# Kernel optimization log

Hardware: AMD Instinct MI355X
Metric: run time of the kernel (lower is better)

## Reference

```python
"""One inference step of a 1-layer hybrid streaming encoder (chunk-causal, CHUNK=64 frames).

Layer: adaLN-modulated RMSNorm -> parallel token mixers on the same normalised input
(A: HGRN2 gated linear recurrence with state expansion; B: chunked attention over own chunk
+ 8 previous chunks with a learned clipped relative-position bias), each branch projected to
D_MODEL, merged by per-channel sigmoid gates from the input, one output projection, gated residual;
then adaLN-modulated RMSNorm -> SwiGLU FFN, gated residual. Final RMSNorm.

Inputs:
  x_prompt (BATCH, SEQ, D_MODEL), x_sample (DEC_BATCH, DEC_SEQ, D_MODEL)
  c_prompt (BATCH, D_MODEL), c_sample (DEC_BATCH, D_MODEL)
  state_hgrn (DEPTH, DEC_BATCH, H_A, DK_A, DV_A)            recurrent matrix state of mixer A
  cache_k, cache_v (DEPTH, DEC_BATCH, min(WINDOW, PAST_LEN), H_B, DH_B)  newest rows of mixer B
  weights (leading DEPTH axis), norm_final (D_MODEL,)
Returns the tuple
  (y_prompt (BATCH, SEQ, D_MODEL),
   y_sample (DEC_BATCH, DEC_SEQ, D_MODEL),
   state_hgrn_prompt (DEPTH, BATCH, H_A, DK_A, DV_A),
   cache_k_prompt, cache_v_prompt (DEPTH, BATCH, min(WINDOW, SEQ), H_B, DH_B),
   state_hgrn_sample (DEPTH, DEC_BATCH, H_A, DK_A, DV_A),
   cache_k_sample, cache_v_sample (DEPTH, DEC_BATCH, DEC_SEQ, H_B, DH_B))
"""
import jax, jax.numpy as jnp
from jax import lax
import numpy as np

D_MODEL = 1024
BATCH = 2
SEQ = 16384
DEPTH = 1
DEC_BATCH = 32
DEC_SEQ = 64
PAST_LEN = 2048

CHUNK = 64
H_A = 4
DK_A = 128
DV_A = 128
K_A = H_A * DK_A
V_A = H_A * DV_A
H_B = 8
DH_B = 64
W_B = H_B * DH_B
N_PAST_CHUNKS = 8
WINDOW = N_PAST_CHUNKS * CHUNK
REL_CLIP = 128
NUM_REL = CHUNK + REL_CLIP
D_FF = -(-8 * D_MODEL // (3 * 256)) * 256
SPLIT_SIZES = [K_A, K_A, V_A, V_A, W_B, W_B, W_B, D_MODEL, D_MODEL]
IN_COLS = int(sum(SPLIT_SIZES))
EPS = 1e-6
NEG = -1e30


def rmsnorm(x, g):
    xf = x.astype(jnp.float32)
    y = xf * lax.rsqrt(jnp.mean(xf * xf, axis=-1, keepdims=True) + EPS) * g.astype(jnp.float32)
    return y.astype(x.dtype)


def hgrn2_recurrence(q, logf, k, v, s0):
    b, l = q.shape[:2]
    c = CHUNK if l % CHUNK == 0 else l
    n = l // c

    def to_chunks(t):
        return t.reshape(b, n, c, *t.shape[2:]).swapaxes(0, 1)

    tri = jnp.tril(jnp.ones((c, c), dtype=bool))

    def step(s, inp):
        qc, lfc, kc, vc = inp
        cum = jnp.cumsum(lfc, axis=1)
        tot = cum[:, -1]
        ref = cum[:, c // 2][:, None]
        a = jnp.einsum('bthk,bshk->bhts', qc * jnp.exp(cum - ref), kc * jnp.exp(ref - cum))
        a = jnp.where(tri, a, 0.0)
        o = (jnp.einsum('bhts,bshv->bthv', a, vc)
             + jnp.einsum('bthk,bhkv->bthv', qc * jnp.exp(cum), s))
        s_new = (jnp.exp(tot)[..., None] * s
                 + jnp.einsum('bshk,bshv->bhkv', kc * jnp.exp(tot[:, None] - cum), vc))
        return s_new, o

    s_fin, o = lax.scan(step, s0, (to_chunks(q), to_chunks(logf), to_chunks(k), to_chunks(v)))
    o = o.swapaxes(0, 1).reshape(b, l, *o.shape[3:])
    return o, s_fin


def band_attention(q, k, v, q_pos, k_pos, rel_bias):
    s = jnp.einsum('bqhd,bkhd->bhqk', q, k).astype(jnp.float32) * (DH_B ** -0.5)
    dist = q_pos[:, None] - k_pos[None, :]
    bias = rel_bias.astype(jnp.float32)[:, jnp.clip(dist, -(CHUNK - 1), REL_CLIP) + (CHUNK - 1)]
    qc = (q_pos // CHUNK)[:, None]
    kc = (k_pos // CHUNK)[None, :]
    mask = (k_pos[None, :] >= 0) & (kc <= qc) & (qc - kc <= N_PAST_CHUNKS)
    s = jnp.where(mask[None, None], s + bias[None], NEG)
    p = jax.nn.softmax(s, axis=-1).astype(v.dtype)
    return jnp.einsum('bhqk,bkhd->bqhd', p, v)


def prompt_band_attention(q, k, v, rel_bias):
    b, l, h, d = q.shape
    n = l // CHUNK
    pad = ((0, 0), (WINDOW, 0), (0, 0), (0, 0))
    kp = jnp.pad(k, pad)
    vp = jnp.pad(v, pad)

    def one_chunk(i):
        start = i * CHUNK
        qc = lax.dynamic_slice_in_dim(q, start, CHUNK, axis=1)
        kc = lax.dynamic_slice_in_dim(kp, start, WINDOW + CHUNK, axis=1)
        vc = lax.dynamic_slice_in_dim(vp, start, WINDOW + CHUNK, axis=1)
        q_pos = start + jnp.arange(CHUNK, dtype=jnp.int32)
        k_pos = start - WINDOW + jnp.arange(WINDOW + CHUNK, dtype=jnp.int32)
        return band_attention(qc, kc, vc, q_pos, k_pos, rel_bias)

    o = lax.map(one_chunk, jnp.arange(n, dtype=jnp.int32))
    return o.swapaxes(0, 1).reshape(b, l, h, d)


def mixer(h, lb, w_in, hgrn_out_norm, w_branch_a, rel_bias, w_branch_b, w_out, s0, kv_cache):
    b, l, _ = h.shape
    p = h @ w_in
    qa, fa, ia, ga, qb, kb, vb, gate_a, gate_b = jnp.split(
        p, list(np.cumsum(SPLIT_SIZES)[:-1]), axis=-1)
    f = lb + (1.0 - lb) * jax.nn.sigmoid(fa.astype(jnp.float32))
    logf = jnp.log(f).reshape(b, l, H_A, DK_A)
    k_a = (1.0 - f).reshape(b, l, H_A, DK_A)
    q_a = jax.nn.silu(qa.astype(jnp.float32)).reshape(b, l, H_A, DK_A)
    v_a = ia.astype(jnp.float32).reshape(b, l, H_A, DV_A)
    o_a, s_fin = hgrn2_recurrence(q_a, logf, k_a, v_a, s0.astype(jnp.float32))
    o_a = o_a * lax.rsqrt(jnp.mean(o_a * o_a, axis=-1, keepdims=True) + EPS)
    o_a = (o_a.reshape(b, l, V_A) * hgrn_out_norm.astype(jnp.float32)).astype(h.dtype)
    y_a = (o_a * jax.nn.silu(ga)) @ w_branch_a
    q_b = qb.reshape(b, l, H_B, DH_B)
    k_b = kb.reshape(b, l, H_B, DH_B)
    v_b = vb.reshape(b, l, H_B, DH_B)
    if kv_cache is None:
        o_b = prompt_band_attention(q_b, k_b, v_b, rel_bias)
        keep = min(WINDOW, l)
        k_rows, v_rows = k_b[:, l - keep:], v_b[:, l - keep:]
    else:
        ck, cv = kv_cache
        w = ck.shape[1]
        q_pos = PAST_LEN + jnp.arange(l, dtype=jnp.int32)
        k_pos = jnp.concatenate([PAST_LEN - w + jnp.arange(w, dtype=jnp.int32), q_pos])
        o_b = band_attention(q_b, jnp.concatenate([ck, k_b], axis=1),
                             jnp.concatenate([cv, v_b], axis=1), q_pos, k_pos, rel_bias)
        k_rows, v_rows = k_b, v_b
    y_b = o_b.reshape(b, l, W_B) @ w_branch_b
    y = (jax.nn.sigmoid(gate_a) * y_a + jax.nn.sigmoid(gate_b) * y_b) @ w_out
    return y, s_fin.astype(h.dtype), k_rows, v_rows


def trunk(x, c, states, caches_k, caches_v, w_ada, b_ada, norm_mix, w_in, hgrn_lb_logits,
          hgrn_out_norm, w_branch_a, rel_bias, w_branch_b, w_out, norm_ffn, w_ffn_in,
          w_ffn_out, norm_final):
    b = x.shape[0]
    lb_all = jnp.cumsum(jax.nn.softmax(hgrn_lb_logits.astype(jnp.float32), axis=0), axis=0)
    new_s, new_k, new_v = [], [], []
    for layer in range(DEPTH):
        mod = jax.nn.silu(c) @ w_ada[layer] + b_ada[layer]
        sh1, sc1, g1, sh2, sc2, g2 = jnp.split(mod[:, None, :], 6, axis=-1)
        h = rmsnorm(x, norm_mix[layer]) * (1.0 + sc1) + sh1
        if states is None:
            s0 = jnp.zeros((b, H_A, DK_A, DV_A), jnp.float32)
            kv = None
        else:
            s0 = states[layer]
            kv = (caches_k[layer], caches_v[layer])
        y, s_fin, k_rows, v_rows = mixer(h, lb_all[layer], w_in[layer], hgrn_out_norm[layer],
                                         w_branch_a[layer], rel_bias[layer], w_branch_b[layer],
                                         w_out[layer], s0, kv)
        x = x + g1 * y
        h = rmsnorm(x, norm_ffn[layer]) * (1.0 + sc2) + sh2
        a, u = jnp.split(h @ w_ffn_in[layer], 2, axis=-1)
        x = x + g2 * ((jax.nn.silu(a) * u) @ w_ffn_out[layer])
        new_s.append(s_fin)
        new_k.append(k_rows)
        new_v.append(v_rows)
    return rmsnorm(x, norm_final), jnp.stack(new_s), jnp.stack(new_k), jnp.stack(new_v)


def setup_inputs(seed: int = 0) -> dict:
    key = jax.random.key(seed)
    ks = jax.random.split(key, 24)
    f32 = jnp.float32

    def nrm(k, shape, scale=1.0):
        return jax.random.normal(k, shape, f32) * scale

    cache_rows = min(WINDOW, PAST_LEN)
    return {
        'x_prompt': nrm(ks[0], (BATCH, SEQ, D_MODEL)),
        'x_sample': nrm(ks[1], (DEC_BATCH, DEC_SEQ, D_MODEL)),
        'c_prompt': nrm(ks[2], (BATCH, D_MODEL)),
        'c_sample': nrm(ks[3], (DEC_BATCH, D_MODEL)),
        'state_hgrn': nrm(ks[4], (DEPTH, DEC_BATCH, H_A, DK_A, DV_A), 0.5),
        'cache_k': nrm(ks[5], (DEPTH, DEC_BATCH, cache_rows, H_B, DH_B)),
        'cache_v': nrm(ks[6], (DEPTH, DEC_BATCH, cache_rows, H_B, DH_B)),
        'w_ada': nrm(ks[7], (DEPTH, D_MODEL, 6 * D_MODEL), 0.5 * D_MODEL ** -0.5),
        'b_ada': nrm(ks[8], (DEPTH, 6 * D_MODEL), 0.02),
        'norm_mix': 1.0 + nrm(ks[9], (DEPTH, D_MODEL), 0.05),
        'w_in': nrm(ks[10], (DEPTH, D_MODEL, IN_COLS), D_MODEL ** -0.5),
        'hgrn_lb_logits': nrm(ks[11], (DEPTH + 1, K_A), 0.1),
        'hgrn_out_norm': 1.0 + nrm(ks[12], (DEPTH, V_A), 0.05),
        'w_branch_a': nrm(ks[13], (DEPTH, V_A, D_MODEL), V_A ** -0.5),
        'rel_bias': nrm(ks[14], (DEPTH, H_B, NUM_REL), 0.5),
        'w_branch_b': nrm(ks[15], (DEPTH, W_B, D_MODEL), W_B ** -0.5),
        'w_out': nrm(ks[16], (DEPTH, D_MODEL, D_MODEL), D_MODEL ** -0.5),
        'norm_ffn': 1.0 + nrm(ks[17], (DEPTH, D_MODEL), 0.05),
        'w_ffn_in': nrm(ks[18], (DEPTH, D_MODEL, 2 * D_FF), D_MODEL ** -0.5),
        'w_ffn_out': nrm(ks[19], (DEPTH, D_FF, D_MODEL), D_FF ** -0.5),
        'norm_final': 1.0 + nrm(ks[20], (D_MODEL,), 0.05),
    }


def reference(x_prompt, x_sample, c_prompt, c_sample, state_hgrn, cache_k, cache_v, w_ada, b_ada,
              norm_mix, w_in, hgrn_lb_logits, hgrn_out_norm, w_branch_a, rel_bias, w_branch_b,
              w_out, norm_ffn, w_ffn_in, w_ffn_out, norm_final):
    y_prompt, s_p, k_p, v_p = trunk(x_prompt, c_prompt, None, None, None, w_ada, b_ada, norm_mix,
                                    w_in, hgrn_lb_logits, hgrn_out_norm, w_branch_a, rel_bias,
                                    w_branch_b, w_out, norm_ffn, w_ffn_in, w_ffn_out, norm_final)
    y_sample, s_s, k_s, v_s = trunk(x_sample, c_sample, state_hgrn, cache_k, cache_v, w_ada, b_ada,
                                    norm_mix, w_in, hgrn_lb_logits, hgrn_out_norm, w_branch_a,
                                    rel_bias, w_branch_b, w_out, norm_ffn, w_ffn_in, w_ffn_out,
                                    norm_final)
    return (y_prompt, y_sample, s_p, k_p, v_p, s_s, k_s, v_s)
```

## Files before the change

### kernel.hip

```cpp
#include <hip/hip_runtime.h>
#include <hip/hip_cooperative_groups.h>
#include <cstdio>
#include <cstdint>
namespace cg = cooperative_groups;
#ifndef PROBE_DUP
#define PROBE_DUP 0
#endif

#define DI __device__ __forceinline__
#define LAS __attribute__((address_space(3)))
typedef unsigned short bf16_t;
typedef short bf16x8 __attribute__((ext_vector_type(8)));
typedef float f32x4 __attribute__((ext_vector_type(4)));
typedef float f32x2 __attribute__((ext_vector_type(2)));
typedef float f32x16 __attribute__((ext_vector_type(16)));
typedef unsigned u32x4 __attribute__((ext_vector_type(4)));
typedef unsigned u32x2 __attribute__((ext_vector_type(2)));
typedef __bf16 bf2_t __attribute__((ext_vector_type(2)));

constexpr int D = 1024, TP = 32768, TS = 2048, T = TP + TS, NCH = T / 64, NBATCH = 34;
constexpr int INC = 5632, FF = 2816;
constexpr float EPS = 1e-6f, LOG2E = 1.4426950408889634f;
constexpr size_t OFF_Y = 0, OFF_SP = (size_t)T * D, OFF_KP = OFF_SP + 131072, OFF_VP = OFF_KP + 524288, OFF_SS = OFF_VP + 524288,
                 OFF_KS = OFF_SS + 2097152, OFF_VS = OFF_KS + 1048576, OUT_TOTAL = OFF_VS + 1048576;
constexpr size_t MiB = 1u << 20;
constexpr size_t WS_MOD = 1 * MiB, WS_DEC = 2 * MiB, WS_SC = 4 * MiB, WS_WADA = 5 * MiB, WS_WIN = 17 * MiB, WS_WAB = 28 * MiB, WS_WO = 30 * MiB,
                 WS_WFI = 32 * MiB, WS_WFO = 43 * MiB, WS_H = 50 * MiB, WS_QOB = 118 * MiB, WS_KA = 186 * MiB, WS_VA = 220 * MiB, WS_GA = 254 * MiB,
                 WS_KB = 288 * MiB, WS_VB = 322 * MiB, WS_CUM = 356 * MiB, WS_SST = 424 * MiB, WS_END = 492 * MiB;
constexpr size_t WS_U = WS_H, WS_M = WS_KA, WS_HID = WS_QOB;
constexpr size_t WS_BAR = 0, BAR_BYTES = 16384;
constexpr int LDS_BYTES = 140 * 1024, LDS_ST_OFF = 136 * 1024;

struct Params {
    const float *x_prompt, *x_sample, *c_prompt, *c_sample, *state, *cache_k, *cache_v, *w_ada, *b_ada, *norm_mix, *w_in, *lb_logits, *out_norm,
                *w_a, *rel_bias, *w_b, *w_out, *norm_ffn, *w_ffn_in, *w_ffn_out, *norm_final;
    float* out; unsigned char* ws;
};

DI int fresh_tid() { int t = threadIdx.x; asm volatile("" : "+v"(t)); return t; }
DI int launder(int v) { asm volatile("" : "+v"(v)); return v; }
DI unsigned pk2(float a, float b) { f32x2 v = {a, b}; bf2_t r = __builtin_convertvector(v, bf2_t); return __builtin_bit_cast(unsigned, r); }
DI float bflo(unsigned u) { return __uint_as_float(u << 16); }
DI float bfhi(unsigned u) { return __uint_as_float(u & 0xffff0000u); }
DI float bf2f(short s) { return __uint_as_float(((unsigned)(unsigned short)s) << 16); }
DI float sigm(float x) { return __builtin_amdgcn_rcpf(1.f + __expf(-x)); }
DI float silu(float x) { return x * sigm(x); }
DI int batch_of(int r) { return r < TP ? (r >> 14) : 2 + ((r - TP) >> 6); }
DI int crow(int reg, int h) { return (reg & 3) + 8 * (reg >> 2) + 4 * h; }
DI bf16x8 pack8(const f32x16& x, int s) {
    u32x4 p; p.x = pk2(x[8 * s], x[8 * s + 1]); p.y = pk2(x[8 * s + 2], x[8 * s + 3]); p.z = pk2(x[8 * s + 4], x[8 * s + 5]); p.w = pk2(x[8 * s + 6], x[8 * s + 7]);
    return __builtin_bit_cast(bf16x8, p);
}
DI bf16x8 pack8f(const float* v) { u32x4 p; p.x = pk2(v[0], v[1]); p.y = pk2(v[2], v[3]); p.z = pk2(v[4], v[5]); p.w = pk2(v[6], v[7]); return __builtin_bit_cast(bf16x8, p); }
DI bf16x8 ident_frag(int ks, int l31, int hf) {
    const int jj = l31 - 16 * ks - 8 * hf; bf16x8 r;
#pragma unroll
    for (int j = 0; j < 8; ++j) r[j] = (j == jj) ? (short)0x3F80 : (short)0;
    return r;
}
#define MFMA32(a, b, c) __builtin_amdgcn_mfma_f32_32x32x16_bf16((a), (b), (c), 0, 0, 0)
DI f32x16 zero16() { f32x16 z;
#pragma unroll
    for (int i = 0; i < 16; ++i) z[i] = 0.f; return z; }

namespace pg8 {
constexpr int BM = 256, BK = 64, HALF = 128, HTB = HALF * BK * 2, STAGE_BYTES = 8 * HTB, NXCD = 8, WGM = 8;
__host__ __device__ __forceinline__ int lds_byte(int r, int c) { const int st = (r >> 4) * 2 + (c >> 5), rr = r & 15, cc = c & 31, ob = rr * 64 + cc * 2; return st * 1024 + (ob ^ (((ob >> 9) & 1) << 5)); }
__host__ __device__ __forceinline__ void stage_rc(int b, int& R, int& C) { const int st = b / 1024, sb = b % 1024, swz = sb ^ (((sb >> 9) & 1) << 5); R = (st >> 1) * 16 + swz / 64; C = (st & 1) * 32 + (swz % 64) / 2; }
__host__ __device__ __forceinline__ int perm32(int rho) { const int n = rho >> 4, i = rho & 15; return 8 * (i >> 2) + 4 * n + (i & 3); }
struct Unit { int pm, pn; };
struct Gemm { const bf16_t* A; const bf16_t* Bt; int M, N, K; };
struct StaticOrder {
    int nM, nN, nwg, G, c;
    __device__ void init(int M, int N, int G_, int c_) { nM = M / BM; nN = N / BM; nwg = nM * nN; G = G_; c = c_; }
    __device__ bool next(int i, Unit& u) const {
        const long L = (long)i * G + c; if (L >= nwg) return false;
        int wgid = (int)L; { const int q = nwg / NXCD, r = nwg % NXCD, xcd = wgid % NXCD, off = wgid / NXCD; wgid = (xcd < r ? xcd * (q + 1) : r * (q + 1) + (xcd - r) * q) + off; }
        const int nig = WGM * nN, gid = wgid / nig, fm = gid * WGM, gsz = (nM - fm) < WGM ? (nM - fm) : WGM;
        u.pm = fm + ((wgid % nig) % gsz); u.pn = (wgid % nig) / gsz; return true;
    }
};
template <class Epi, class Sched, bool ALIGN_EPI = false, bool SP2 = false>
__device__ __forceinline__ void gemm_phase(LAS unsigned char* lds, const Gemm g, const Sched& S, const Epi& E) {
    const int tid = fresh_tid(), wid = __builtin_amdgcn_readfirstlane(tid >> 6), lane = tid & 63, wr = wid >> 2, wc = wid & 3, fr = lane & 15, fq = lane >> 4;
    const int K = g.K, nt = K / BK;
    unsigned voffA[2], voffB[2];
#pragma unroll
    for (int i = 0; i < 2; ++i) { int R, C; stage_rc(tid * 16 + i * 8192, R, C); const int Rb = Epi::PERM ? ((R & ~31) + perm32(R & 31)) : R;
        voffA[i] = (unsigned)(R * K + C) * 2u; voffB[i] = (unsigned)(Rb * K + C) * 2u; }
    const size_t kstep = (size_t)(BK * 2);
    const size_t hstep = (size_t)HALF * K * 2;
    const size_t tstep = 2 * hstep;
    const unsigned ldsw = (unsigned)wid * 1024u;
    const int aoff = lds_byte(wr * 64 + fr, fq * 8), boff = lds_byte(wc * 32 + fr, fq * 8);
#define PG8_SA(b, h) (((b) * 2 + (h)) * HTB)
#define PG8_SB(b, h) ((4 + (b) * 2 + (h)) * HTB)
#define PG8_STAGE(bufoff, gbase, voff) do { _Pragma("unroll") for (int _i = 0; _i < 2; ++_i) \
        __builtin_amdgcn_global_load_lds((const unsigned*)((const char*)(gbase) + (voff)[_i]), (LAS unsigned*)(lds + (bufoff) + ldsw + _i * 8192), 16, 0, 0); } while (0)
#define PG8_LDA(dst, b, h) do { _Pragma("unroll") for (int m = 0; m < 4; ++m) _Pragma("unroll") for (int k = 0; k < 2; ++k) dst[m][k] = *(const LAS bf16x8*)(lds + PG8_SA(b, h) + aoff + m * 2048 + k * 1024); } while (0)
#define PG8_LDB(dst, b, h) do { _Pragma("unroll") for (int n = 0; n < 2; ++n) _Pragma("unroll") for (int k = 0; k < 2; ++k) dst[n][k] = *(const LAS bf16x8*)(lds + PG8_SB(b, h) + boff + n * 2048 + k * 1024); } while (0)
#define PG8_MMA(ai, bj, At, Bt) do { __builtin_amdgcn_s_setprio(1); _Pragma("unroll") for (int m = 0; m < 4; ++m) _Pragma("unroll") for (int n = 0; n < 2; ++n) _Pragma("unroll") for (int k = 0; k < 2; ++k) \
        acc[ai][bj][m][n] = __builtin_amdgcn_mfma_f32_16x16x32_bf16(Bt[n][k], At[m][k], acc[ai][bj][m][n], 0, 0, 0); __builtin_amdgcn_s_setprio(0); } while (0)
#define PG8_WAIT_V(n) asm volatile("s_waitcnt vmcnt(" #n ")" ::: "memory")
#define PG8_WAIT_L(n) asm volatile("s_waitcnt lgkmcnt(" #n ")" ::: "memory")
#define PG8_BAR __builtin_amdgcn_s_barrier()
#define PG8_SCHED __builtin_amdgcn_sched_barrier(0)
    Unit cur, nxt; int ui = 0;
    if (!S.next(0, cur)) return;
    f32x4 acc[2][2][4][2];
#pragma unroll
    for (int a = 0; a < 2; ++a)
#pragma unroll
        for (int b = 0; b < 2; ++b)
#pragma unroll
            for (int m = 0; m < 4; ++m)
#pragma unroll
                for (int n = 0; n < 2; ++n) acc[a][b][m][n] = (f32x4){0.f, 0.f, 0.f, 0.f};
    bf16x8 At[4][2], B0[2][2], B1[2][2];
    const char* cA = (const char*)g.A + (size_t)cur.pm * tstep; const char* cB = (const char*)g.Bt + (size_t)cur.pn * tstep;
    if constexpr (SP2) {
        PG8_STAGE(PG8_SB(0, 0), cB, voffB); PG8_STAGE(PG8_SB(0, 1), cB + hstep, voffB); PG8_STAGE(PG8_SA(0, 0), cA, voffA); PG8_STAGE(PG8_SA(0, 1), cA + hstep, voffA);
        if (wr == 1) PG8_BAR;
        PG8_WAIT_V(2); PG8_BAR;
        PG8_STAGE(PG8_SB(1, 0), cB + kstep, voffB); PG8_STAGE(PG8_SA(1, 0), cA + kstep, voffA); PG8_STAGE(PG8_SB(1, 1), cB + hstep + kstep, voffB);
        PG8_WAIT_V(6); PG8_BAR;
    } else {
        PG8_STAGE(PG8_SB(0, 0), cB, voffB); PG8_STAGE(PG8_SA(0, 0), cA, voffA); PG8_STAGE(PG8_SB(0, 1), cB + hstep, voffB); PG8_STAGE(PG8_SA(0, 1), cA + hstep, voffA);
        if (wr == 1) PG8_BAR;
        PG8_WAIT_V(4); PG8_BAR;
        PG8_STAGE(PG8_SB(1, 0), cB + kstep, voffB); PG8_STAGE(PG8_SA(1, 0), cA + kstep, voffA); PG8_STAGE(PG8_SB(1, 1), cB + hstep + kstep, voffB);
        PG8_WAIT_V(6); PG8_BAR;
    }
    for (;;) {
        const bool has_next = S.next(ui + 1, nxt);
        const char* nA = has_next ? (const char*)g.A + (size_t)nxt.pm * tstep : cA; const char* nB = has_next ? (const char*)g.Bt + (size_t)nxt.pn * tstep : cB;
        for (int t = 0; t < nt; t += 2) {
            if constexpr (Epi::MIDK) { if (t == nt / 2) E.mid(acc, cur, wr, wc, fr, fq); }
            const bool last = (t == nt - 2);
            const char* a1 = cA + (size_t)(t + 1) * kstep;
            const char* a2 = last ? nA : cA + (size_t)(t + 2) * kstep; const char* b2 = last ? nB : cB + (size_t)(t + 2) * kstep;
            const char* a3 = a2 + kstep; const char* b3 = b2 + kstep;
            if constexpr (SP2) {
            PG8_LDB(B0, 0, 0); PG8_LDB(B1, 0, 1); PG8_SCHED; PG8_LDA(At, 0, 0); PG8_STAGE(PG8_SA(1, 1), a1 + hstep, voffA);
            PG8_WAIT_V(8); PG8_WAIT_L(0); PG8_BAR; PG8_MMA(0, 0, At, B0); PG8_MMA(0, 1, At, B1); PG8_BAR; PG8_SCHED;
            PG8_LDA(At, 0, 1); PG8_STAGE(PG8_SB(0, 0), b2, voffB); PG8_STAGE(PG8_SB(0, 1), b2 + hstep, voffB); PG8_STAGE(PG8_SA(0, 0), a2, voffA);
            PG8_WAIT_V(8); PG8_WAIT_L(0); PG8_BAR; PG8_MMA(1, 0, At, B0); PG8_MMA(1, 1, At, B1); PG8_BAR; PG8_SCHED;
            PG8_LDB(B0, 1, 0); PG8_LDB(B1, 1, 1); PG8_SCHED; PG8_LDA(At, 1, 0); PG8_STAGE(PG8_SA(0, 1), a2 + hstep, voffA);
            PG8_WAIT_V(8); PG8_WAIT_L(0); PG8_BAR; PG8_MMA(0, 0, At, B0); PG8_MMA(0, 1, At, B1); PG8_BAR; PG8_SCHED;
            PG8_LDA(At, 1, 1); PG8_STAGE(PG8_SB(1, 0), b3, voffB); PG8_STAGE(PG8_SB(1, 1), b3 + hstep, voffB); PG8_STAGE(PG8_SA(1, 0), a3, voffA);
            PG8_WAIT_V(8); PG8_WAIT_L(0); PG8_BAR; PG8_MMA(1, 0, At, B0); PG8_MMA(1, 1, At, B1); PG8_BAR; PG8_SCHED;
            } else {
            PG8_LDB(B0, 0, 0); PG8_SCHED; PG8_LDA(At, 0, 0); PG8_STAGE(PG8_SA(1, 1), a1 + hstep, voffA);
            PG8_WAIT_L(8); PG8_BAR; PG8_WAIT_L(0); PG8_MMA(0, 0, At, B0); PG8_BAR; PG8_SCHED;
            PG8_LDB(B1, 0, 1); PG8_STAGE(PG8_SB(0, 0), b2, voffB);
            PG8_BAR; PG8_WAIT_L(0); PG8_MMA(0, 1, At, B1); PG8_BAR;
            PG8_LDA(At, 0, 1); PG8_STAGE(PG8_SA(0, 0), a2, voffA);
            PG8_BAR; PG8_WAIT_L(0); PG8_MMA(1, 0, At, B0); PG8_BAR; PG8_SCHED;
            PG8_STAGE(PG8_SB(0, 1), b2 + hstep, voffB);
            PG8_WAIT_V(6); PG8_BAR; PG8_MMA(1, 1, At, B1); PG8_BAR;
            PG8_LDB(B0, 1, 0); PG8_SCHED; PG8_LDA(At, 1, 0); PG8_STAGE(PG8_SA(0, 1), a2 + hstep, voffA);
            PG8_WAIT_L(8); PG8_BAR; PG8_WAIT_L(0); PG8_MMA(0, 0, At, B0); PG8_BAR; PG8_SCHED;
            PG8_LDB(B1, 1, 1); PG8_STAGE(PG8_SB(1, 0), b3, voffB);
            PG8_BAR; PG8_WAIT_L(0); PG8_MMA(0, 1, At, B1); PG8_BAR;
            PG8_LDA(At, 1, 1); PG8_STAGE(PG8_SA(1, 0), a3, voffA);
            PG8_BAR; PG8_WAIT_L(0); PG8_MMA(1, 0, At, B0); PG8_BAR; PG8_SCHED;
            PG8_STAGE(PG8_SB(1, 1), b3 + hstep, voffB);
            PG8_WAIT_V(6); PG8_BAR; PG8_MMA(1, 1, At, B1); PG8_BAR;
            }
        }
        if constexpr (ALIGN_EPI) { if (wr == 0) PG8_BAR; }
        E(acc, cur, wr, wc, fr, fq);
        if (!has_next) break;
#pragma unroll
        for (int a = 0; a < 2; ++a)
#pragma unroll
            for (int b = 0; b < 2; ++b)
#pragma unroll
                for (int m = 0; m < 4; ++m)
#pragma unroll
                    for (int n = 0; n < 2; ++n) acc[a][b][m][n] = (f32x4){0.f, 0.f, 0.f, 0.f};
        cur = nxt; cA = nA; cB = nB; ++ui;
        if constexpr (ALIGN_EPI) { if (wr == 1) PG8_BAR; }
    }
    PG8_WAIT_V(0);
    if constexpr (!ALIGN_EPI) { if (wr == 0) PG8_BAR; }
    PG8_BAR;
#undef PG8_SA
#undef PG8_SB
#undef PG8_STAGE
#undef PG8_LDA
#undef PG8_LDB
#undef PG8_MMA
#undef PG8_WAIT_V
#undef PG8_WAIT_L
#undef PG8_BAR
#undef PG8_SCHED
}
}
using pg8::Unit;
typedef f32x4 Acc[2][2][4][2];

DI u32x4 pack_row8(const f32x4& v0, const f32x4& v1) { u32x4 w; w.x = pk2(v0[0], v0[1]); w.y = pk2(v0[2], v0[3]); w.z = pk2(v1[0], v1[1]); w.w = pk2(v1[2], v1[3]); return w; }

struct EpiMod {
    static constexpr bool PERM = false, MIDK = false;
    float* mod; const float* bias;
    DI void operator()(Acc& acc, const Unit& u, int wr, int wc, int fr, int fq) const {
        { const int t_ = fresh_tid(); fr = t_ & 15; fq = (t_ >> 4) & 3; }
        if (u.pm != 0 || wr != 0) return;
#pragma unroll
        for (int m = 0; m < 3; ++m) { const int r = 16 * m + fr; if (r < NBATCH) {
#pragma unroll
            for (int bj = 0; bj < 2; ++bj)
#pragma unroll
                for (int n = 0; n < 2; ++n) { const int col = u.pn * 256 + bj * 128 + wc * 32 + n * 16 + 4 * fq;
                    *(f32x4*)(mod + (size_t)r * 6144 + col) = acc[0][bj][m][n] + *(const f32x4*)(bias + col); } } }
    }
};

struct EpiIn {
    static constexpr bool PERM = true, MIDK = false;
    bf16_t *QOB, *KA, *VA, *GA, *KB, *VB, *SGA, *SGB; float *CUM, *DEC; const float* lbl; float* out;
    DI void operator()(Acc& acc, const Unit& u, int wr, int wc, int fr, int fq) const {
        { const int t_ = fresh_tid(); fr = t_ & 15; fq = (t_ >> 4) & 3; }
        const int pn = u.pn, rt = wr * 64 + fr, row0 = u.pm * 256 + rt, cw = wc * 32 + 8 * fq, lane = fq * 16 + fr;
        if (pn >= 14) {
            const size_t o0 = (size_t)row0 * 1024 + (pn - 14) * 128 + cw;
#pragma unroll
            for (int ai = 0; ai < 2; ++ai)
#pragma unroll
                for (int m = 0; m < 4; ++m) { f32x4 r0, r1, b0, b1;
#pragma unroll
                    for (int j = 0; j < 4; ++j) { b0[j] = sigm(acc[ai][1][m][0][j]); b1[j] = sigm(acc[ai][1][m][1][j]);
                        r0[j] = sigm(acc[ai][0][m][0][j]) * __builtin_amdgcn_rcpf(b0[j]); r1[j] = sigm(acc[ai][0][m][1][j]) * __builtin_amdgcn_rcpf(b1[j]); }
                    const size_t o = o0 + (size_t)(ai * 128 + m * 16) * 1024;
                    *(u32x4*)(SGA + o) = pack_row8(r0, r1); *(u32x4*)(SGB + o) = pack_row8(b0, b1); __builtin_amdgcn_sched_barrier(0); }
            return;
        }
        const int seg = pn >> 1, col0 = (pn & 1) * 256 + cw;
        if (seg == 1) {
#pragma unroll
            for (int bj = 0; bj < 2; ++bj) {
                float lb[2][4];
#pragma unroll
                for (int n = 0; n < 2; ++n)
#pragma unroll
                    for (int j = 0; j < 4; ++j) { const int c = col0 + bj * 128 + 4 * n + j; lb[n][j] = __builtin_amdgcn_rcpf(1.f + __expf(lbl[512 + c] - lbl[c])); }
#pragma unroll
                for (int ai = 0; ai < 2; ++ai) {
                    const size_t rbase = (size_t)(u.pm * 256 + ai * 128 + wr * 64 + launder(fr)) * 512 + col0 + bj * 128;
#pragma unroll
                    for (int m = 0; m < 4; ++m) { f32x4 k0, k1;
#pragma unroll
                        for (int j = 0; j < 4; ++j) {
                            float f = lb[0][j] + (1.f - lb[0][j]) * sigm(acc[ai][bj][m][0][j]); k0[j] = 1.f - f; acc[ai][bj][m][0][j] = __logf(f);
                            f = lb[1][j] + (1.f - lb[1][j]) * sigm(acc[ai][bj][m][1][j]); k1[j] = 1.f - f; acc[ai][bj][m][1][j] = __logf(f); }
                        *(u32x4*)(KA + rbase + (size_t)m * 16 * 512) = pack_row8(k0, k1); }
                    __builtin_amdgcn_sched_barrier(0);
#pragma unroll
                    for (int n = 0; n < 2; ++n)
#pragma unroll
                        for (int j = 0; j < 4; ++j) { float carry = 0.f;
#pragma unroll
                            for (int m = 0; m < 4; ++m) { float v = acc[ai][bj][m][n][j];
                                v += __int_as_float(__builtin_amdgcn_update_dpp(0, __float_as_int(v), 0x111, 0xf, 0xf, false));
                                v += __int_as_float(__builtin_amdgcn_update_dpp(0, __float_as_int(v), 0x112, 0xf, 0xf, false));
                                v += __int_as_float(__builtin_amdgcn_update_dpp(0, __float_as_int(v), 0x114, 0xf, 0xf, false));
                                v += __int_as_float(__builtin_amdgcn_update_dpp(0, __float_as_int(v), 0x118, 0xf, 0xf, false));
                                v += carry; carry = __shfl(v, lane | 15); acc[ai][bj][m][n][j] = v; } }
                    __builtin_amdgcn_sched_barrier(0);
#pragma unroll
                    for (int m = 0; m < 4; ++m) { float* cp = CUM + rbase + (size_t)m * 16 * 512; *(f32x4*)cp = acc[ai][bj][m][0]; *(f32x4*)(cp + 4) = acc[ai][bj][m][1]; }
                    if (fr == 15) {
#pragma unroll
                        for (int n = 0; n < 2; ++n) { f32x4 e;
#pragma unroll
                            for (int j = 0; j < 4; ++j) e[j] = __expf(acc[ai][bj][3][n][j]);
                            *(f32x4*)(DEC + (size_t)(u.pm * 4 + ai * 2 + wr) * 512 + col0 + bj * 128 + 4 * n) = e; } }
                    __builtin_amdgcn_sched_barrier(0);
                }
            }
            return;
        }
        bf16_t* dst; int pitch = 512; float* o32 = nullptr;
        switch (seg) {
            case 0: dst = QOB + col0; pitch = 1024; break;
            case 2: dst = VA + col0; break;
            case 3: dst = GA + col0; break;
            case 4: dst = QOB + 512 + col0; pitch = 1024; break;
            case 5: dst = KB + col0; break;
            default: dst = VB + col0; break;
        }
        if (seg >= 5) {
            if (u.pm >= 128) o32 = out + (seg == 5 ? OFF_KS : OFF_VS) + (size_t)((u.pm - 128) * 256 + rt) * 512 + col0;
            else if ((u.pm & 63) >= 62) o32 = out + (seg == 5 ? OFF_KP : OFF_VP) + (size_t)((u.pm >> 6) * 512 + ((u.pm & 63) - 62) * 256 + rt) * 512 + col0;
        }
        const bool act = (seg == 0 || seg == 3);
#pragma unroll
        for (int ai = 0; ai < 2; ++ai)
#pragma unroll
            for (int m = 0; m < 4; ++m)
#pragma unroll
                for (int bj = 0; bj < 2; ++bj) { f32x4 v0 = acc[ai][bj][m][0], v1 = acc[ai][bj][m][1];
                    if (act) {
#pragma unroll
                        for (int j = 0; j < 4; ++j) { v0[j] = silu(v0[j]); v1[j] = silu(v1[j]); } }
                    *(u32x4*)(dst + (size_t)(row0 + ai * 128 + m * 16) * pitch + bj * 128) = pack_row8(v0, v1);
                    if (o32) { float* op = o32 + (size_t)(ai * 128 + m * 16) * 512 + bj * 128; *(f32x4*)op = v0; *(f32x4*)(op + 4) = v1; } __builtin_amdgcn_sched_barrier(0); }
    }
};

struct EpiMerge {
    static constexpr bool PERM = true, MIDK = true;
    const bf16_t *SGR, *SGB; bf16_t* Mo;
    DI void mid(Acc& acc, const Unit& u, int wr, int wc, int fr, int fq) const {
        { const int t_ = fresh_tid(); fr = t_ & 15; fq = (t_ >> 4) & 3; }
        const size_t base = (size_t)(u.pm * 256 + wr * 64 + fr) * 1024 + u.pn * 256 + wc * 32 + 8 * fq;
#pragma unroll
        for (int ai = 0; ai < 2; ++ai) { u32x4 a[4][2];
#pragma unroll
            for (int m = 0; m < 4; ++m)
#pragma unroll
                for (int bj = 0; bj < 2; ++bj) a[m][bj] = *(const u32x4*)(SGR + base + (size_t)(ai * 128 + m * 16) * 1024 + bj * 128);
#pragma unroll
            for (int m = 0; m < 4; ++m)
#pragma unroll
                for (int bj = 0; bj < 2; ++bj)
#pragma unroll
                    for (int j = 0; j < 4; ++j) { acc[ai][bj][m][j >> 1][(j & 1) * 2] *= bflo(a[m][bj][j]); acc[ai][bj][m][j >> 1][(j & 1) * 2 + 1] *= bfhi(a[m][bj][j]); }
            __builtin_amdgcn_sched_barrier(0); }
    }
    DI void operator()(Acc& acc, const Unit& u, int wr, int wc, int fr, int fq) const {
        { const int t_ = fresh_tid(); fr = t_ & 15; fq = (t_ >> 4) & 3; }
        const size_t base = (size_t)(u.pm * 256 + wr * 64 + fr) * 1024 + u.pn * 256 + wc * 32 + 8 * fq;
#pragma unroll
        for (int ai = 0; ai < 2; ++ai) { u32x4 b[4][2];
#pragma unroll
            for (int m = 0; m < 4; ++m)
#pragma unroll
                for (int bj = 0; bj < 2; ++bj) b[m][bj] = *(const u32x4*)(SGB + base + (size_t)(ai * 128 + m * 16) * 1024 + bj * 128);
#pragma unroll
            for (int m = 0; m < 4; ++m)
#pragma unroll
                for (int bj = 0; bj < 2; ++bj) { f32x4 v0 = acc[ai][bj][m][0], v1 = acc[ai][bj][m][1]; const u32x4 g = b[m][bj];
                    v0[0] *= bflo(g[0]); v0[1] *= bfhi(g[0]); v0[2] *= bflo(g[1]); v0[3] *= bfhi(g[1]);
                    v1[0] *= bflo(g[2]); v1[1] *= bfhi(g[2]); v1[2] *= bflo(g[3]); v1[3] *= bfhi(g[3]);
                    *(u32x4*)(Mo + base + (size_t)(ai * 128 + m * 16) * 1024 + bj * 128) = pack_row8(v0, v1); }
            __builtin_amdgcn_sched_barrier(0); }
    }
};

struct EpiRes {
    static constexpr bool PERM = false, MIDK = false;
    const float *xp, *xs; float* out; const float* gmod;
    DI void operator()(Acc& acc, const Unit& u, int wr, int wc, int fr, int fq) const {
        { const int t_ = fresh_tid(); fr = t_ & 15; fq = (t_ >> 4) & 3; }
        const int colb = u.pn * 256 + wc * 32 + 4 * fq;
#pragma unroll
        for (int ai = 0; ai < 2; ++ai) { const int r0 = u.pm * 256 + ai * 128 + wr * 64 + fr;
            const float* g = gmod + (size_t)batch_of(r0) * 6144 + colb; const float* xr = (r0 < TP ? xp + (size_t)r0 * D : xs + (size_t)(r0 - TP) * D) + colb; float* orow = out + (size_t)r0 * D + colb;
            f32x4 gv[2][2], xv[4][2][2];
#pragma unroll
            for (int bj = 0; bj < 2; ++bj)
#pragma unroll
                for (int n = 0; n < 2; ++n) gv[bj][n] = *(const f32x4*)(g + bj * 128 + n * 16);
#pragma unroll
            for (int m = 0; m < 4; ++m)
#pragma unroll
                for (int bj = 0; bj < 2; ++bj)
#pragma unroll
                    for (int n = 0; n < 2; ++n) xv[m][bj][n] = *(const f32x4*)(xr + (size_t)m * 16 * D + bj * 128 + n * 16);
#pragma unroll
            for (int m = 0; m < 4; ++m)
#pragma unroll
                for (int bj = 0; bj < 2; ++bj)
#pragma unroll
                    for (int n = 0; n < 2; ++n) *(f32x4*)(orow + (size_t)m * 16 * D + bj * 128 + n * 16) = xv[m][bj][n] + gv[bj][n] * acc[ai][bj][m][n];
            __builtin_amdgcn_sched_barrier(0); }
    }
};

struct EpiFfnIn {
    static constexpr bool PERM = true, MIDK = false;
    bf16_t* HID;
    DI void operator()(Acc& acc, const Unit& u, int wr, int wc, int fr, int fq) const {
        { const int t_ = fresh_tid(); fr = t_ & 15; fq = (t_ >> 4) & 3; }
        bf16_t* base = HID + (size_t)(u.pm * 256 + wr * 64 + fr) * FF + u.pn * 128 + wc * 32 + 8 * fq;
#pragma unroll
        for (int ai = 0; ai < 2; ++ai)
#pragma unroll
            for (int m = 0; m < 4; ++m) { f32x4 v0, v1;
#pragma unroll
                for (int j = 0; j < 4; ++j) { v0[j] = silu(acc[ai][0][m][0][j]) * acc[ai][1][m][0][j]; v1[j] = silu(acc[ai][0][m][1][j]) * acc[ai][1][m][1][j]; }
                *(u32x4*)(base + (size_t)(ai * 128 + m * 16) * FF) = pack_row8(v0, v1); __builtin_amdgcn_sched_barrier(0); }
    }
};

DI void transpose_item(const float* W, int N, bf16_t* WT, int pitch, int koff, int k0, int n0, int drow0, LAS float* scr, int lane) {
#pragma unroll 8
    for (int i = 0; i < 32; ++i) { const int kk = 2 * i + (lane >> 5); scr[kk * 33 + (lane & 31)] = W[(size_t)(k0 + kk) * N + n0 + (lane & 31)]; }
    asm volatile("s_waitcnt lgkmcnt(0)" ::: "memory");
    const int c = lane & 7;
#pragma unroll
    for (int j = 0; j < 4; ++j) { const int n = (lane >> 3) + 8 * j; const LAS float* s = scr + (8 * c) * 33 + n;
        u32x4 o; o.x = pk2(s[0 * 33], s[1 * 33]); o.y = pk2(s[2 * 33], s[3 * 33]); o.z = pk2(s[4 * 33], s[5 * 33]); o.w = pk2(s[6 * 33], s[7 * 33]);
        *(u32x4*)(WT + (size_t)(drow0 + n) * pitch + koff + k0 + 8 * c) = o; }
    asm volatile("s_waitcnt lgkmcnt(0)" ::: "memory");
}
DI void phase_prep(const Params& p, LAS unsigned char* lds) {
    const int tid = fresh_tid(), lane = tid & 63, wave = __builtin_amdgcn_readfirstlane(tid >> 6);
    LAS float* scr = (LAS float*)(lds + wave * 16384);
    const int gw = blockIdx.x * 8 + wave, NGW = gridDim.x * 8;
    unsigned char* ws = p.ws;
    constexpr int I_ADA = 16 * 192, I_IN = 16 * 176, I_A = 8 * 32, I_O = 16 * 32, I_FI = 16 * 176, I_FO = 44 * 32;
    constexpr int NIT = I_ADA + I_IN + 2 * I_A + I_O + I_FI + I_FO;
    for (int it = gw; it < NIT; it += NGW) {
        int r = it;
        if (r < I_ADA) { const int kb = r / 192, nb = r % 192; transpose_item(p.w_ada, 6144, (bf16_t*)(ws + WS_WADA), 1024, 0, 64 * kb, 32 * nb, 32 * nb, scr, lane); continue; } r -= I_ADA;
        if (r < I_IN) { const int kb = r / 176, nb = r % 176, n0 = 32 * nb; int dr = n0;
            if (n0 >= 3584) { const int j = n0 < 4608 ? n0 - 3584 : n0 - 4608; dr = 3584 + 256 * (j >> 7) + (j & 127) + (n0 < 4608 ? 0 : 128); }
            transpose_item(p.w_in, INC, (bf16_t*)(ws + WS_WIN), 1024, 0, 64 * kb, n0, dr, scr, lane); continue; } r -= I_IN;
        if (r < I_A) { const int kb = r / 32, nb = r % 32; transpose_item(p.w_a, 1024, (bf16_t*)(ws + WS_WAB), 1024, 0, 64 * kb, 32 * nb, 32 * nb, scr, lane); continue; } r -= I_A;
        if (r < I_A) { const int kb = r / 32, nb = r % 32; transpose_item(p.w_b, 1024, (bf16_t*)(ws + WS_WAB), 1024, 512, 64 * kb, 32 * nb, 32 * nb, scr, lane); continue; } r -= I_A;
        if (r < I_O) { const int kb = r / 32, nb = r % 32; transpose_item(p.w_out, 1024, (bf16_t*)(ws + WS_WO), 1024, 0, 64 * kb, 32 * nb, 32 * nb, scr, lane); continue; } r -= I_O;
        if (r < I_FI) { const int kb = r / 176, nb = r % 176; const int n0 = 32 * nb; const int j0 = n0 < FF ? n0 : n0 - FF;
            transpose_item(p.w_ffn_in, INC, (bf16_t*)(ws + WS_WFI), 1024, 0, 64 * kb, n0, 256 * (j0 >> 7) + (j0 & 127) + (n0 < FF ? 0 : 128), scr, lane); continue; } r -= I_FI;
        { const int kb = r / 32, nb = r % 32; transpose_item(p.w_ffn_out, 1024, (bf16_t*)(ws + WS_WFO), FF, 0, 64 * kb, 32 * nb, 32 * nb, scr, lane); }
    }
    bf16_t* SC = (bf16_t*)(ws + WS_SC);
    for (int i = blockIdx.x * 512 + tid; i < 256 * 1024 / 2; i += gridDim.x * 512) { const int row = (2 * i) >> 10, col = (2 * i) & 1023; float a = 0.f, b = 0.f;
        if (row < NBATCH) { const float* c = row < 2 ? p.c_prompt + row * D : p.c_sample + (row - 2) * D; a = silu(c[col]); b = silu(c[col + 1]); }
        ((unsigned*)SC)[i] = pk2(a, b); }
}

DI float wave_sum(float v) {
#pragma unroll
    for (int o = 1; o < 64; o <<= 1) v += __shfl_xor(v, o);
    return v;
}
DI void phase_norm_mod(const float* xp, const float* xs, const float* nw, const float* mod, int sh_off, int sc_off, bf16_t* H) {
    const int tid = fresh_tid(), lane = tid & 63, wave = __builtin_amdgcn_readfirstlane(tid >> 6);
    const int gw = blockIdx.x * 8 + wave, NGW = gridDim.x * 8;
    for (int r = gw; r < T; r += NGW) {
        const float* xr = r < TP ? xp + (size_t)r * D : xs + (size_t)(r - TP) * D; const float* mb = mod + (size_t)batch_of(r) * 6144;
        f32x4 v[4]; float s = 0.f;
#pragma unroll
        for (int j = 0; j < 4; ++j) { v[j] = *(const f32x4*)(xr + 4 * lane + 256 * j); s += (v[j][0] * v[j][0] + v[j][1] * v[j][1]) + (v[j][2] * v[j][2] + v[j][3] * v[j][3]); }
        const float rstd = __builtin_amdgcn_rsqf(wave_sum(s) * (1.f / D) + EPS);
#pragma unroll
        for (int j = 0; j < 4; ++j) { const int col = 4 * lane + 256 * j; const f32x4 w = *(const f32x4*)(nw + col), sc = *(const f32x4*)(mb + sc_off + col), sh = *(const f32x4*)(mb + sh_off + col);
            const f32x4 h = v[j] * rstd * w * (sc + 1.f) + sh; u32x2 o; o.x = pk2(h[0], h[1]); o.y = pk2(h[2], h[3]);
            *(u32x2*)(H + (size_t)r * D + col) = o; }
    }
}
DI void phase_final_norm(float* y, const float* nw) {
    const int tid = fresh_tid(), lane = tid & 63, wave = __builtin_amdgcn_readfirstlane(tid >> 6);
    const int gw = blockIdx.x * 8 + wave, NGW = gridDim.x * 8;
    for (int r = gw; r < T; r += NGW) { float* yr = y + (size_t)r * D;
        f32x4 v[4]; float s = 0.f;
#pragma unroll
        for (int j = 0; j < 4; ++j) { v[j] = *(const f32x4*)(yr + 4 * lane + 256 * j); s += (v[j][0] * v[j][0] + v[j][1] * v[j][1]) + (v[j][2] * v[j][2] + v[j][3] * v[j][3]); }
        const float rstd = __builtin_amdgcn_rsqf(wave_sum(s) * (1.f / D) + EPS);
#pragma unroll
        for (int j = 0; j < 4; ++j) { const int col = 4 * lane + 256 * j; *(f32x4*)(yr + col) = v[j] * rstd * *(const f32x4*)(nw + col); }
    }
}

DI void hgrn_u_item(const Params& p, int item, int lane) {
    const int c = item >> 5, rem = item & 31, h = rem >> 3, kt = (rem >> 1) & 3, vh = rem & 1, l31 = lane & 31, hf = lane >> 5;
    const float* CUM = (const float*)(p.ws + WS_CUM); const bf16_t* KA = (const bf16_t*)(p.ws + WS_KA); const bf16_t* VA = (const bf16_t*)(p.ws + WS_VA); bf16_t* U = (bf16_t*)(p.ws + WS_U);
    const int kcol = h * 128 + 32 * kt + l31;
    const float tot = CUM[(size_t)(c * 64 + 63) * 512 + kcol];
    bf16x8 kdf[2][2];
#pragma unroll
    for (int st = 0; st < 2; ++st) { f32x16 kd;
#pragma unroll
        for (int r = 0; r < 16; ++r) { const size_t idx = (size_t)(c * 64 + 32 * st + crow(r, hf)) * 512 + kcol; kd[r] = bf2f((short)KA[idx]) * __expf(tot - CUM[idx]); }
        kdf[st][0] = pack8(kd, 0); kdf[st][1] = pack8(kd, 1); }
    const bf16x8 id0 = ident_frag(0, l31, hf), id1 = ident_frag(1, l31, hf);
#pragma unroll
    for (int vtl = 0; vtl < 2; ++vtl) { const int vt = 2 * vh + vtl; f32x16 dacc = zero16();
#pragma unroll
        for (int st = 0; st < 2; ++st) { const bf16_t* vp = VA + (size_t)(c * 64 + 32 * st + l31) * 512 + h * 128 + 32 * vt + 8 * hf;
            f32x16 vx = zero16(); vx = MFMA32(*(const bf16x8*)vp, id0, vx); vx = MFMA32(*(const bf16x8*)(vp + 16), id1, vx);
            dacc = MFMA32(kdf[st][0], pack8(vx, 0), dacc); dacc = MFMA32(kdf[st][1], pack8(vx, 1), dacc); }
        bf16_t* up = U + ((size_t)(c * 4 + h) * 128 + 32 * vt + l31) * 128 + 32 * kt + 4 * hf;
#pragma unroll
        for (int g = 0; g < 4; ++g) { u32x2 o; o.x = pk2(dacc[4 * g], dacc[4 * g + 1]); o.y = pk2(dacc[4 * g + 2], dacc[4 * g + 3]); *(u32x2*)(up + 8 * g) = o; }
    }
}

DI void scan_prompt_item(const Params& p, int item, int lane) {
    const int bh = item >> 6, vp = item & 63, b = bh >> 2, h = bh & 3, kg = lane & 31, v0 = 2 * vp + (lane >> 5);
    const float* __restrict__ DEC = (const float*)(p.ws + WS_DEC) + (size_t)b * 256 * 512 + h * 128 + 4 * kg;
    const bf16_t* __restrict__ U = (const bf16_t*)(p.ws + WS_U) + ((size_t)(b * 256 * 4 + h) * 128 + v0) * 128 + 4 * kg;
    bf16_t* __restrict__ SST = (bf16_t*)(p.ws + WS_SST) + ((size_t)(b * 256 * 4 + h) * 128 + v0) * 128 + 4 * kg;
    f32x4 S0 = {0.f, 0.f, 0.f, 0.f};
    for (int n0 = 0; n0 < 256; n0 += 32) {
        f32x4 d[32]; u32x2 u[32];
#pragma unroll
        for (int i = 0; i < 32; ++i) { d[i] = *(const f32x4*)(DEC + (size_t)(n0 + i) * 512); u[i] = *(const u32x2*)(U + (size_t)(n0 + i) * 4 * 128 * 128); }
#pragma unroll
        for (int i = 0; i < 32; ++i) { u32x2 s; s.x = pk2(S0[0], S0[1]); s.y = pk2(S0[2], S0[3]); *(u32x2*)(SST + (size_t)(n0 + i) * 4 * 128 * 128) = s;
            S0[0] = d[i][0] * S0[0] + bflo(u[i].x); S0[1] = d[i][1] * S0[1] + bfhi(u[i].x); S0[2] = d[i][2] * S0[2] + bflo(u[i].y); S0[3] = d[i][3] * S0[3] + bfhi(u[i].y); }
    }
    float* sp = p.out + OFF_SP + ((size_t)bh * 128 + 4 * kg) * 128;
#pragma unroll
    for (int i = 0; i < 4; ++i) sp[(size_t)i * 128 + v0] = S0[i];
}
DI void scan_sample_item(const Params& p, int item, int lane) {
    const int bh = item >> 5, vq = item & 31, bs = bh >> 2, h = bh & 3, kg = lane & 31, vv = lane >> 5, c = 512 + bs;
    const float* DEC = (const float*)(p.ws + WS_DEC); const bf16_t* U = (const bf16_t*)(p.ws + WS_U); bf16_t* SST = (bf16_t*)(p.ws + WS_SST);
    const f32x4 d = *(const f32x4*)(DEC + (size_t)c * 512 + h * 128 + 4 * kg);
    const float* s0 = p.state + ((size_t)bh * 128 + 4 * kg) * 128; float* so = p.out + OFF_SS + ((size_t)bh * 128 + 4 * kg) * 128;
#pragma unroll
    for (int e = 0; e < 2; ++e) { const int v = 4 * vq + 2 * e + vv; const size_t o = ((size_t)(c * 4 + h) * 128 + v) * 128 + 4 * kg;
        const u32x2 u = *(const u32x2*)(U + o); f32x4 S;
#pragma unroll
        for (int i = 0; i < 4; ++i) S[i] = s0[(size_t)i * 128 + v];
        u32x2 s; s.x = pk2(S[0], S[1]); s.y = pk2(S[2], S[3]); *(u32x2*)(SST + o) = s;
        so[v] = d[0] * S[0] + bflo(u.x); so[128 + v] = d[1] * S[1] + bfhi(u.x); so[256 + v] = d[2] * S[2] + bflo(u.y); so[384 + v] = d[3] * S[3] + bfhi(u.y); }
}

constexpr size_t WS_CKB = 492 * MiB, WS_CVB = 5 * MiB;
DI void attn_item(const Params& p, int item, int lane, const LAS float* biasl, bf16_t* obase = nullptr, int opitch = 1024) {
    const int c = item >> 4, h = (item >> 1) & 7, qh = item & 1, l31 = lane & 31, hf = lane >> 5;
    bf16_t* qptr = (bf16_t*)(p.ws + WS_QOB) + (size_t)(c * 64 + qh * 32 + l31) * 1024 + 512 + h * 64;
    const bf16_t* KB = (const bf16_t*)(p.ws + WS_KB); const bf16_t* VB = (const bf16_t*)(p.ws + WS_VB);
    bf16x8 qf[4];
#pragma unroll
    for (int ks = 0; ks < 4; ++ks) qf[ks] = *(const bf16x8*)(qptr + 16 * ks + 8 * hf);
    const bf16x8 id0 = ident_frag(0, l31, hf), id1 = ident_frag(1, l31, hf);
    const LAS float* bl = biasl + h * 192;
    f32x16 OT0 = zero16(), OT1 = zero16(); float mrun = -1e30f, lsum = 0.f;
    int nchunk, db0; size_t own_first; const bf16_t *ck = KB, *cv = VB; int ncache = 0;
    if (c < 512) { const int n = c & 255, j0 = n < 8 ? n : 8; nchunk = j0 + 1; db0 = 64 * j0 + 32 * qh; own_first = (size_t)(c - j0) * 64; }
    else { nchunk = 9; ncache = 8; db0 = 512 + 32 * qh; own_first = (size_t)c * 64 - 512; ck = (const bf16_t*)(p.ws + WS_CKB) + (size_t)(c - 512) * 512 * 512 - own_first * 512; cv = (const bf16_t*)(p.ws + WS_CVB) + (size_t)(c - 512) * 512 * 512 - own_first * 512; }
    const size_t lo = (size_t)l31 * 512 + h * 64 + 8 * hf;
    u32x4 nk[2][4], nv[2][4];
#define ATT_LOAD(jj_) do { const size_t ro_ = (own_first + 64 * (jj_)) * 512 + lo; const bf16_t* kb_ = ((jj_) < ncache ? ck : KB) + ro_; const bf16_t* vb_ = ((jj_) < ncache ? cv : VB) + ro_; \
        _Pragma("unroll") for (int t = 0; t < 2; ++t) _Pragma("unroll") for (int ks = 0; ks < 4; ++ks) { nk[t][ks] = *(const u32x4*)(kb_ + t * 32 * 512 + 16 * ks); nv[t][ks] = *(const u32x4*)(vb_ + t * 32 * 512 + 16 * ks); } } while (0)
    ATT_LOAD(0);
    for (int jj = 0; jj < nchunk; ++jj) {
        bf16x8 kf[2][4], vf[2][4];
#pragma unroll
        for (int t = 0; t < 2; ++t)
#pragma unroll
            for (int ks = 0; ks < 4; ++ks) { kf[t][ks] = __builtin_bit_cast(bf16x8, nk[t][ks]); vf[t][ks] = __builtin_bit_cast(bf16x8, nv[t][ks]); }
        if (jj + 1 < nchunk) ATT_LOAD(jj + 1);
        f32x16 sa = zero16(), sb = zero16();
#pragma unroll
        for (int ks = 0; ks < 4; ++ks) { sa = MFMA32(kf[0][ks], qf[ks], sa); sb = MFMA32(kf[1][ks], qf[ks], sb); }
        const int dmin = db0 - 64 * jj - 63; float mt = -1e30f;
        if (dmin >= 128) { const float bc = bl[191];
#pragma unroll
            for (int r = 0; r < 16; ++r) { sa[r] = sa[r] * (0.125f * LOG2E) + bc; sb[r] = sb[r] * (0.125f * LOG2E) + bc; mt = fmaxf(mt, fmaxf(sa[r], sb[r])); }
        } else { const int dbase = db0 - 64 * jj + l31;
#pragma unroll
            for (int r = 0; r < 16; ++r) { int d0 = dbase - crow(r, hf), d1 = d0 - 32; d0 = d0 > 128 ? 128 : d0; d1 = d1 > 128 ? 128 : d1;
                sa[r] = sa[r] * (0.125f * LOG2E) + bl[d0 + 63]; sb[r] = sb[r] * (0.125f * LOG2E) + bl[d1 + 63]; mt = fmaxf(mt, fmaxf(sa[r], sb[r])); }
        }
        mt = fmaxf(mt, __shfl_xor(mt, 32));
        const float mnew = fmaxf(mrun, mt), alpha = __builtin_amdgcn_exp2f(mrun - mnew); mrun = mnew;
        float ps = 0.f;
#pragma unroll
        for (int r = 0; r < 16; ++r) { sa[r] = __builtin_amdgcn_exp2f(sa[r] - mnew); sb[r] = __builtin_amdgcn_exp2f(sb[r] - mnew); ps += sa[r] + sb[r]; }
        lsum = lsum * alpha + ps;
#pragma unroll
        for (int r = 0; r < 16; ++r) { OT0[r] *= alpha; OT1[r] *= alpha; }
        const bf16x8 pa0 = pack8(sa, 0), pa1 = pack8(sa, 1), pb0 = pack8(sb, 0), pb1 = pack8(sb, 1);
        f32x16 va0 = zero16(), va1 = zero16(), vb0 = zero16(), vb1 = zero16();
        va0 = MFMA32(vf[0][0], id0, va0); vb0 = MFMA32(vf[1][0], id0, vb0); va1 = MFMA32(vf[0][2], id0, va1); vb1 = MFMA32(vf[1][2], id0, vb1);
        va0 = MFMA32(vf[0][1], id1, va0); vb0 = MFMA32(vf[1][1], id1, vb0); va1 = MFMA32(vf[0][3], id1, va1); vb1 = MFMA32(vf[1][3], id1, vb1);
        OT0 = MFMA32(pack8(va0, 0), pa0, OT0); OT1 = MFMA32(pack8(va1, 0), pa0, OT1);
        OT0 = MFMA32(pack8(va0, 1), pa1, OT0); OT1 = MFMA32(pack8(va1, 1), pa1, OT1);
        OT0 = MFMA32(pack8(vb0, 0), pb0, OT0); OT1 = MFMA32(pack8(vb1, 0), pb0, OT1);
        OT0 = MFMA32(pack8(vb0, 1), pb1, OT0); OT1 = MFMA32(pack8(vb1, 1), pb1, OT1);
    }
#undef ATT_LOAD
    lsum += __shfl_xor(lsum, 32); const float inv = 1.f / lsum;
    if (obase) qptr = obase + (size_t)(c * 64 + qh * 32 + l31) * opitch + h * 64;
#pragma unroll
    for (int g = 0; g < 4; ++g) { u32x2 o; o.x = pk2(OT0[4 * g] * inv, OT0[4 * g + 1] * inv); o.y = pk2(OT0[4 * g + 2] * inv, OT0[4 * g + 3] * inv); *(u32x2*)(qptr + 8 * g + 4 * hf) = o;
        o.x = pk2(OT1[4 * g] * inv, OT1[4 * g + 1] * inv); o.y = pk2(OT1[4 * g + 2] * inv, OT1[4 * g + 3] * inv); *(u32x2*)(qptr + 32 + 8 * g + 4 * hf) = o; }
}

DI void hgrn_out_item(const Params& p, int item, int lane, bf16_t* obase = nullptr) {
    const int c = item >> 3, h = (item >> 1) & 3, tt = item & 1, l31 = lane & 31, hf = lane >> 5;
    const float* CUM = (const float*)(p.ws + WS_CUM); const bf16_t* KA = (const bf16_t*)(p.ws + WS_KA); const bf16_t* VA = (const bf16_t*)(p.ws + WS_VA);
    const bf16_t* GA = (const bf16_t*)(p.ws + WS_GA); const bf16_t* SST = (const bf16_t*)(p.ws + WS_SST);
    const int trow = c * 64 + 32 * tt + l31;
    bf16_t* qap = (bf16_t*)(p.ws + WS_QOB) + (size_t)trow * 1024 + h * 128;
    const float* cumt = CUM + (size_t)trow * 512 + h * 128; const float* refp = CUM + (size_t)(c * 64 + 32) * 512 + h * 128;
    bf16x8 qd1[8], qd2[8];
#pragma unroll
    for (int ks = 0; ks < 8; ++ks) { const int k0 = 16 * ks + 8 * hf; const bf16x8 q8 = *(const bf16x8*)(qap + k0);
        const f32x4 c0 = *(const f32x4*)(cumt + k0), c1 = *(const f32x4*)(cumt + k0 + 4), r0 = *(const f32x4*)(refp + k0), r1 = *(const f32x4*)(refp + k0 + 4);
        float a[8], b[8];
#pragma unroll
        for (int j = 0; j < 8; ++j) { const float q = bf2f(q8[j]), cu = j < 4 ? c0[j & 3] : c1[j & 3], rf = j < 4 ? r0[j & 3] : r1[j & 3]; a[j] = q * __expf(cu - rf); b[j] = q * __expf(cu); }
        qd1[ks] = pack8f(a); qd2[ks] = pack8f(b); }
    f32x16 OT[4];
#pragma unroll
    for (int vt = 0; vt < 4; ++vt) OT[vt] = zero16();
    const bf16_t* sp = SST + ((size_t)(c * 4 + h) * 128 + l31) * 128 + 8 * hf;
#pragma unroll
    for (int vt = 0; vt < 4; ++vt)
#pragma unroll
        for (int ks = 0; ks < 8; ++ks) OT[vt] = MFMA32(*(const bf16x8*)(sp + (size_t)vt * 32 * 128 + 16 * ks), qd2[ks], OT[vt]);
    const bf16x8 id0 = ident_frag(0, l31, hf), id1 = ident_frag(1, l31, hf);
    for (int st = 0; st <= tt; ++st) {
        const int srow = c * 64 + 32 * st + l31; const bf16_t* kap = KA + (size_t)srow * 512 + h * 128; const float* cums = CUM + (size_t)srow * 512 + h * 128;
        f32x16 X = zero16();
#pragma unroll
        for (int ks = 0; ks < 8; ++ks) { const int k0 = 16 * ks + 8 * hf; const bf16x8 k8 = *(const bf16x8*)(kap + k0);
            const f32x4 c0 = *(const f32x4*)(cums + k0), c1 = *(const f32x4*)(cums + k0 + 4), r0 = *(const f32x4*)(refp + k0), r1 = *(const f32x4*)(refp + k0 + 4);
            float a[8];
#pragma unroll
            for (int j = 0; j < 8; ++j) { const float cu = j < 4 ? c0[j & 3] : c1[j & 3], rf = j < 4 ? r0[j & 3] : r1[j & 3]; a[j] = bf2f(k8[j]) * __expf(rf - cu); }
            X = MFMA32(pack8f(a), qd1[ks], X); }
        if (st == tt) {
#pragma unroll
            for (int r = 0; r < 16; ++r) if (crow(r, hf) > l31) X[r] = 0.f; }
        const bf16x8 xf0 = pack8(X, 0), xf1 = pack8(X, 1);
        const bf16_t* vp = VA + (size_t)srow * 512 + h * 128 + 8 * hf;
#pragma unroll
        for (int vt = 0; vt < 4; ++vt) { f32x16 vx = zero16(); vx = MFMA32(*(const bf16x8*)(vp + 32 * vt), id0, vx); vx = MFMA32(*(const bf16x8*)(vp + 32 * vt + 16), id1, vx);
            OT[vt] = MFMA32(pack8(vx, 0), xf0, OT[vt]); OT[vt] = MFMA32(pack8(vx, 1), xf1, OT[vt]); }
    }
    float ss = 0.f;
#pragma unroll
    for (int vt = 0; vt < 4; ++vt)
#pragma unroll
        for (int r = 0; r < 16; ++r) ss += OT[vt][r] * OT[vt][r];
    ss += __shfl_xor(ss, 32);
    const float rstd = __builtin_amdgcn_rsqf(ss * (1.f / 128.f) + EPS);
    const bf16_t* gap = GA + (size_t)trow * 512 + h * 128; const float* onp = p.out_norm + h * 128;
    if (obase) qap = obase + (size_t)trow * 512 + h * 128;
#pragma unroll
    for (int vt = 0; vt < 4; ++vt)
#pragma unroll
        for (int g = 0; g < 4; ++g) { const int v0 = 32 * vt + 8 * g + 4 * hf; const f32x4 on = *(const f32x4*)(onp + v0); const u32x2 ga = *(const u32x2*)(gap + v0);
            u32x2 o; o.x = pk2(OT[vt][4 * g] * rstd * on[0] * bflo(ga.x), OT[vt][4 * g + 1] * rstd * on[1] * bfhi(ga.x));
            o.y = pk2(OT[vt][4 * g + 2] * rstd * on[2] * bflo(ga.y), OT[vt][4 * g + 3] * rstd * on[3] * bfhi(ga.y)); *(u32x2*)(qap + v0) = o; }
}


#define XB_TMO      128
#define XB_XCNT(j)  (256  + 64 * (j))
#define XB_XSUB(j)  (1280 + 64 * (j))
#define XB_XGEN(j)  (2304 + 64 * (j))
#define XB_TOP      3328
#define XB_TOPGEN   3392
#define XCD_BAR_WORDS 3456
#define XB_SPIN_CAP (1u << 18)
DI unsigned xb_ld(unsigned* p)              { return __hip_atomic_load(p, __ATOMIC_RELAXED, __HIP_MEMORY_SCOPE_AGENT); }
DI unsigned xb_add(unsigned* p, unsigned v) { return __hip_atomic_fetch_add(p, v, __ATOMIC_RELAXED, __HIP_MEMORY_SCOPE_AGENT); }
DI unsigned xb_xcc_id() { return (unsigned)__builtin_amdgcn_s_getreg((3 << 11) | 20) & 0xFu; }
#define XB_SPIN(cond, bar) do { unsigned _sp = 0; while (cond) { __builtin_amdgcn_s_sleep(1); \
    if ((++_sp & 255u) == 0u) { if (xb_ld(&(bar)[XB_TMO])) break; if (_sp > XB_SPIN_CAP) { atomicAdd(&(bar)[XB_TMO], 1u); break; } } } } while (0)
struct XcdBarrier { unsigned* bar; unsigned x; volatile LAS unsigned* st; };
DI XcdBarrier xcd_barrier_post(unsigned* bar, volatile LAS unsigned* st) {
    XcdBarrier b; b.bar = bar; b.x = xb_xcc_id(); b.st = st;
    if (threadIdx.x == 0) (void)xb_add(&bar[XB_XCNT(b.x)], 1u);
    return b;
}
DI void xcd_barrier_complete(unsigned* bar, unsigned x, unsigned& nloc, unsigned& nx) {
    const unsigned G = gridDim.x * gridDim.y * gridDim.z;
    unsigned sum, cnt, mine, sp = 0u;
    for (;;) {
        sum = 0u; cnt = 0u; mine = 0u;
#pragma unroll
        for (unsigned j = 0; j < 16; ++j) { const unsigned c = xb_ld(&bar[XB_XCNT(j)]); sum += c; cnt += (c > 0u) ? 1u : 0u; mine = (j == x) ? c : mine; }
        if (sum == G) break;
        __builtin_amdgcn_s_sleep(1);
        if ((++sp & 255u) == 0u) { if (xb_ld(&bar[XB_TMO])) break; if (sp > XB_SPIN_CAP) { atomicAdd(&bar[XB_TMO], 1u); break; } }
    }
    nloc = mine > 0u ? mine : 1u; nx = cnt > 0u ? cnt : 1u;
}
DI void xcd_barrier(const XcdBarrier& b) {
    asm volatile("s_waitcnt vmcnt(0)" ::: "memory");
    __syncthreads();
    if (threadIdx.x == 0) {
        unsigned* bar = b.bar;
        __builtin_amdgcn_s_waitcnt(0);
        unsigned nloc = b.st[0], nx = b.st[1];
        if (nloc == 0u) { xcd_barrier_complete(bar, b.x, nloc, nx); b.st[0] = nloc; b.st[1] = nx; }
        const unsigned old = xb_add(&bar[XB_XSUB(b.x)], 1u);
        const unsigned gen = old / nloc;
        if (old + 1u == (gen + 1u) * nloc) {
            __builtin_amdgcn_fence(__ATOMIC_RELEASE, "agent");
            asm volatile("s_waitcnt vmcnt(0)" ::: "memory");
            const unsigned og = xb_add(&bar[XB_TOP], 1u);
            const unsigned tg = og / nx;
            if (og + 1u == (tg + 1u) * nx) xb_add(&bar[XB_TOPGEN], 1u);
            else XB_SPIN(xb_ld(&bar[XB_TOPGEN]) == tg, bar);
            __builtin_amdgcn_fence(__ATOMIC_ACQUIRE, "agent");
            xb_add(&bar[XB_XGEN(b.x)], 1u);
            asm volatile("s_waitcnt vmcnt(0)" ::: "memory");
        } else {
            XB_SPIN(xb_ld(&bar[XB_XGEN(b.x)]) == gen, bar);
            __builtin_amdgcn_fence(__ATOMIC_ACQUIRE, "agent");
            asm volatile("s_waitcnt vmcnt(0)" ::: "memory");
        }
    }
    __syncthreads();
}

__global__ void __launch_bounds__(512, 2) fwd_megakernel(Params p) {
    extern __shared__ __attribute__((aligned(16))) unsigned char lds_raw[];
    LAS unsigned char* lds = (LAS unsigned char*)lds_raw;
    cg::grid_group grid = cg::this_grid();
    const int G = gridDim.x, bx = blockIdx.x;
    volatile LAS unsigned* bst = (volatile LAS unsigned*)(lds + LDS_ST_OFF);
    if (threadIdx.x < 2) bst[threadIdx.x] = 0u;
    __syncthreads();
    const XcdBarrier xbar = xcd_barrier_post((unsigned*)(p.ws + WS_BAR), bst);
#define GRID_BAR() xcd_barrier(xbar)
    unsigned char* ws = p.ws;
    float* MOD = (float*)(ws + WS_MOD); bf16_t* H = (bf16_t*)(ws + WS_H);

    phase_prep(p, lds);
    grid.sync();
    { pg8::Gemm g{(const bf16_t*)(ws + WS_SC), (const bf16_t*)(ws + WS_WADA), 256, 6144, 1024}; pg8::StaticOrder S; S.init(256, 6144, G, bx);
      EpiMod E{MOD, p.b_ada}; pg8::gemm_phase<EpiMod, pg8::StaticOrder, true, true>(lds, g, S, E); }
    GRID_BAR();
    phase_norm_mod(p.x_prompt, p.x_sample, p.norm_mix, MOD, 0, 1024, H);
#if PROBE_DUP == 1
    GRID_BAR(); phase_norm_mod(p.x_prompt, p.x_sample, p.norm_mix, MOD, 0, 1024, H);
#endif
#if PROBE_DUP == 10
    GRID_BAR(); GRID_BAR(); GRID_BAR(); GRID_BAR(); GRID_BAR(); GRID_BAR(); GRID_BAR(); GRID_BAR(); GRID_BAR(); GRID_BAR();
#endif
    GRID_BAR();
    { pg8::Gemm g{H, (const bf16_t*)(ws + WS_WIN), T, INC, 1024}; pg8::StaticOrder S; S.init(T, INC, G, bx);
      EpiIn E{(bf16_t*)(ws + WS_QOB), (bf16_t*)(ws + WS_KA), (bf16_t*)(ws + WS_VA), (bf16_t*)(ws + WS_GA), (bf16_t*)(ws + WS_KB), (bf16_t*)(ws + WS_VB),
              (bf16_t*)(p.out), (bf16_t*)(p.out) + (size_t)T * 1024, (float*)(ws + WS_CUM), (float*)(ws + WS_DEC), p.lb_logits, p.out};
      pg8::gemm_phase<EpiIn, pg8::StaticOrder, true, true>(lds, g, S, E);
#if PROBE_DUP == 2
      GRID_BAR(); pg8::gemm_phase<EpiIn, pg8::StaticOrder, true, true>(lds, g, S, E);
#endif
    }
    GRID_BAR();
    {
        const int tid = fresh_tid(), lane = tid & 63, wave = __builtin_amdgcn_readfirstlane(tid >> 6);
        LAS float* biasl = (LAS float*)lds;
        LAS unsigned* pullw = (LAS unsigned*)(lds + LDS_ST_OFF + 16);
        const bool xaw = (G & 7) == 0;
        const int att_x = bx & 7, att_ncu = xaw ? (G >> 3) : G, att_j = xaw ? (bx >> 3) : bx, att_n = xaw ? 68 * 16 : NCH * 16;
        const int A_tot = (att_n - att_j + att_ncu - 1) / att_ncu, A3 = (A_tot * 12) / 34, A4 = (A_tot * 6) / 34, A5 = A_tot - A3 - A4;
#define PULL(k_) do { int k__ = 0; if (lane == 0) k__ = (int)__hip_atomic_fetch_add(pullw, 1u, __ATOMIC_RELAXED, __HIP_MEMORY_SCOPE_WORKGROUP); k_ = __builtin_amdgcn_readfirstlane(k__); } while (0)
#define ATT_RUN(a_) do { const int idx_ = att_j + att_ncu * (a_); if (idx_ < att_n) { int it_ = idx_; if (xaw) { const int cc_ = idx_ >> 4; it_ = (cc_ < 64 ? 64 * att_x + cc_ : 512 + 4 * att_x + (cc_ - 64)) * 16 + (idx_ & 15); } \
            attn_item(p, it_, lane, biasl); } } while (0)
        for (int i = tid; i < 8 * 192; i += 512) biasl[i] = p.rel_bias[i] * LOG2E;
        if (tid == 0) *pullw = 0u;
        __syncthreads();
        { const int nU = (NCH * 32 - bx + G - 1) / G;
          for (;;) { int k; PULL(k); const int kk = k / 6;
              if (k % 6 == 5 && kk < A3) { ATT_RUN(kk); continue; }
              const int u = k - (kk < A3 ? kk : A3);
              if (u >= nU) { if (kk >= A3) break; continue; }
              hgrn_u_item(p, bx + G * u, lane); } }
        { bf16_t* CKB = (bf16_t*)(ws + WS_CKB); bf16_t* CVB = (bf16_t*)(ws + WS_CVB); constexpr int NV8 = 32 * 512 * 512 / 8;
          for (int i = bx * 512 + tid; i < 2 * NV8; i += G * 512) { const bool isv = i >= NV8; const int e = (isv ? i - NV8 : i) * 8; const float* src = (isv ? p.cache_v : p.cache_k) + e;
              const f32x4 a = *(const f32x4*)src, b = *(const f32x4*)(src + 4); *(u32x4*)((isv ? CVB : CKB) + e) = pack_row8(a, b); } }
        GRID_BAR();
        if (tid == 0) *pullw = 0u;
        __syncthreads();
        if (wave < 2) { for (int it = wave * G + bx; it < 512; it += 2 * G) scan_prompt_item(p, it, lane); }
        else { for (int it = (wave - 2) * G + bx; it < 4096; it += 6 * G) scan_sample_item(p, it, lane); }
        for (;;) { int k; PULL(k); if (k >= A4) break; ATT_RUN(A3 + k); }
        GRID_BAR();
        if (tid == 0) *pullw = 0u;
        __syncthreads();
        { const int nO = (NCH * 8 - bx + G - 1) / G;
          for (;;) { int k; PULL(k); const int kk = k / 2;
              if ((k & 1) && kk < A5) { ATT_RUN(A3 + A4 + kk); continue; }
              const int u = k - (kk < A5 ? kk : A5);
              if (u >= nO) { if (kk >= A5) break; continue; }
              hgrn_out_item(p, bx + G * u, lane); } }
#undef PULL
#undef ATT_RUN
    }
    GRID_BAR();
    { pg8::Gemm g{(const bf16_t*)(ws + WS_QOB), (const bf16_t*)(ws + WS_WAB), T, 1024, 1024}; pg8::StaticOrder S; S.init(T, 1024, G, bx);
      EpiMerge E{(const bf16_t*)(p.out), (const bf16_t*)(p.out) + (size_t)T * 1024, (bf16_t*)(ws + WS_M)};
      pg8::gemm_phase<EpiMerge, pg8::StaticOrder, true, true>(lds, g, S, E); }
    GRID_BAR();
    { pg8::Gemm g{(const bf16_t*)(ws + WS_M), (const bf16_t*)(ws + WS_WO), T, 1024, 1024}; pg8::StaticOrder S; S.init(T, 1024, G, bx);
      EpiRes E{p.x_prompt, p.x_sample, p.out, MOD + 2048}; pg8::gemm_phase<EpiRes, pg8::StaticOrder, true, true>(lds, g, S, E);
#if PROBE_DUP == 7
      GRID_BAR(); pg8::gemm_phase<EpiRes, pg8::StaticOrder, true, true>(lds, g, S, E);
#endif
    }
    GRID_BAR();
    phase_norm_mod(p.out, p.out + (size_t)TP * D, p.norm_ffn, MOD, 3072, 4096, H);
    GRID_BAR();
    { pg8::Gemm g{H, (const bf16_t*)(ws + WS_WFI), T, INC, 1024}; pg8::StaticOrder S; S.init(T, INC, G, bx);
      EpiFfnIn E{(bf16_t*)(ws + WS_HID)}; pg8::gemm_phase<EpiFfnIn, pg8::StaticOrder, true, true>(lds, g, S, E);
#if PROBE_DUP == 9
      GRID_BAR(); pg8::gemm_phase<EpiFfnIn, pg8::StaticOrder, true, true>(lds, g, S, E);
#endif
    }
    GRID_BAR();
    { pg8::Gemm g{(const bf16_t*)(ws + WS_HID), (const bf16_t*)(ws + WS_WFO), T, 1024, FF}; pg8::StaticOrder S; S.init(T, 1024, G, bx);
      EpiRes E{p.out, p.out + (size_t)TP * D, p.out, MOD + 5120}; pg8::gemm_phase<EpiRes, pg8::StaticOrder, true, true>(lds, g, S, E); }
    GRID_BAR();
    phase_final_norm(p.out, p.norm_final);
}

extern "C" void kernel_launch(void* const* d_in, const int* in_sizes, int n_in, void* d_out, int out_size, void* d_ws, size_t ws_size, hipStream_t stream) {
    static int grid = 0;
    if (grid == 0) {
        if (n_in != 21 || (size_t)out_size != OUT_TOTAL || ws_size < WS_END + 16 * MiB) { fprintf(stderr, "kernel_launch: unexpected sizes n_in %d out %d ws %zu\n", n_in, out_size, ws_size); grid = -1; return; }
        int dev = 0, cus = 0, per = 0;
        (void)hipGetDevice(&dev); (void)hipDeviceGetAttribute(&cus, hipDeviceAttributeMultiprocessorCount, dev);
        (void)hipFuncSetAttribute((const void*)fwd_megakernel, hipFuncAttributeMaxDynamicSharedMemorySize, LDS_BYTES);
        (void)hipOccupancyMaxActiveBlocksPerMultiprocessor(&per, (const void*)fwd_megakernel, 512, LDS_BYTES);
        if (per < 1) per = 1;
        grid = cus * per; fprintf(stderr, "kernel_launch: grid %d (cus %d x %d)\n", grid, cus, per);
    }
    if (grid < 0) return;
    if (hipMemsetAsync((char*)d_ws + WS_BAR, 0, BAR_BYTES, stream) != hipSuccess) { fprintf(stderr, "kernel_launch: memset failed\n"); return; }
    Params p{};
    const float** f = (const float**)&p;
    for (int i = 0; i < 21; ++i) f[i] = (const float*)d_in[i];
    p.out = (float*)d_out; p.ws = (unsigned char*)d_ws;
    void* args[] = {&p};
    hipError_t e = hipLaunchCooperativeKernel((const void*)fwd_megakernel, dim3(grid), dim3(512), args, LDS_BYTES, stream);
    if (e != hipSuccess) fprintf(stderr, "cooperative launch failed: %s (grid %d)\n", hipGetErrorString(e), grid);
}
```

Before: 1.978 ms.

## Store residual stream in bf16, restructure attention tiles and scan phases

The residual outputs of the two GEMM epilogues are now written as bf16 into workspace instead of fp32 into the output, and the FFN norm and final norm read that bf16 stream. This halves residual traffic but adds rounding error to the residual path. Attention now processes 32-row key tiles and converts the fp32 KV cache to bf16 inline, replacing a separate cache-conversion pass. The atomic work-pulling scheduler that interleaved attention with hgrn u/out items is replaced by separate static phases with extra grid barriers, and the prompt scan now handles two value columns per lane in a simple loop.

```diff
diff --git a/kernel.hip b/kernel.hip
--- a/kernel.hip
+++ b/kernel.hip
@@ -27,7 +27,7 @@
 constexpr size_t WS_MOD = 1 * MiB, WS_DEC = 2 * MiB, WS_SC = 4 * MiB, WS_WADA = 5 * MiB, WS_WIN = 17 * MiB, WS_WAB = 28 * MiB, WS_WO = 30 * MiB,
                  WS_WFI = 32 * MiB, WS_WFO = 43 * MiB, WS_H = 50 * MiB, WS_QOB = 118 * MiB, WS_KA = 186 * MiB, WS_VA = 220 * MiB, WS_GA = 254 * MiB,
                  WS_KB = 288 * MiB, WS_VB = 322 * MiB, WS_CUM = 356 * MiB, WS_SST = 424 * MiB, WS_END = 492 * MiB;
-constexpr size_t WS_U = WS_H, WS_M = WS_KA, WS_HID = WS_QOB;
+constexpr size_t WS_U = WS_H, WS_M = WS_KA, WS_HID = WS_KA, WS_X1B = WS_QOB, WS_X2B = WS_H;
 constexpr size_t WS_BAR = 0, BAR_BYTES = 16384;
 constexpr int LDS_BYTES = 140 * 1024, LDS_ST_OFF = 136 * 1024;
 
@@ -350,32 +350,42 @@
     }
 };
 
-struct EpiRes {
-    static constexpr bool PERM = false, MIDK = false;
-    const float *xp, *xs; float* out; const float* gmod;
+template <bool BASE_BF16> struct EpiRes {
+    static constexpr bool PERM = true, MIDK = false;
+    const float *xp, *xs; const bf16_t* xb; bf16_t* xo; const float* gmod;
     DI void operator()(Acc& acc, const Unit& u, int wr, int wc, int fr, int fq) const {
         { const int t_ = fresh_tid(); fr = t_ & 15; fq = (t_ >> 4) & 3; }
-        const int colb = u.pn * 256 + wc * 32 + 4 * fq;
+        const int colb = u.pn * 256 + wc * 32 + 8 * fq;
 #pragma unroll
         for (int ai = 0; ai < 2; ++ai) { const int r0 = u.pm * 256 + ai * 128 + wr * 64 + fr;
-            const float* g = gmod + (size_t)batch_of(r0) * 6144 + colb; const float* xr = (r0 < TP ? xp + (size_t)r0 * D : xs + (size_t)(r0 - TP) * D) + colb; float* orow = out + (size_t)r0 * D + colb;
-            f32x4 gv[2][2], xv[4][2][2];
-#pragma unroll
-            for (int bj = 0; bj < 2; ++bj)
-#pragma unroll
-                for (int n = 0; n < 2; ++n) gv[bj][n] = *(const f32x4*)(g + bj * 128 + n * 16);
-#pragma unroll
-            for (int m = 0; m < 4; ++m)
-#pragma unroll
-                for (int bj = 0; bj < 2; ++bj)
-#pragma unroll
-                    for (int n = 0; n < 2; ++n) xv[m][bj][n] = *(const f32x4*)(xr + (size_t)m * 16 * D + bj * 128 + n * 16);
-#pragma unroll
-            for (int m = 0; m < 4; ++m)
-#pragma unroll
-                for (int bj = 0; bj < 2; ++bj)
-#pragma unroll
-                    for (int n = 0; n < 2; ++n) *(f32x4*)(orow + (size_t)m * 16 * D + bj * 128 + n * 16) = xv[m][bj][n] + gv[bj][n] * acc[ai][bj][m][n];
+            const float* g = gmod + (size_t)batch_of(r0) * 6144 + colb;
+            f32x4 gv[2][2];
+#pragma unroll
+            for (int bj = 0; bj < 2; ++bj) { gv[bj][0] = *(const f32x4*)(g + bj * 128); gv[bj][1] = *(const f32x4*)(g + bj * 128 + 4); }
+            bf16_t* orow = xo + (size_t)r0 * D + colb;
+            if constexpr (BASE_BF16) {
+                const bf16_t* xr = xb + (size_t)r0 * D + colb; u32x4 xv[4][2];
+#pragma unroll
+                for (int m = 0; m < 4; ++m)
+#pragma unroll
+                    for (int bj = 0; bj < 2; ++bj) xv[m][bj] = *(const u32x4*)(xr + (size_t)m * 16 * D + bj * 128);
+#pragma unroll
+                for (int m = 0; m < 4; ++m)
+#pragma unroll
+                    for (int bj = 0; bj < 2; ++bj) { const u32x4 x = xv[m][bj]; const f32x4 a0 = acc[ai][bj][m][0] * gv[bj][0], a1 = acc[ai][bj][m][1] * gv[bj][1];
+                        f32x4 v0 = {bflo(x[0]) + a0[0], bfhi(x[0]) + a0[1], bflo(x[1]) + a0[2], bfhi(x[1]) + a0[3]}, v1 = {bflo(x[2]) + a1[0], bfhi(x[2]) + a1[1], bflo(x[3]) + a1[2], bfhi(x[3]) + a1[3]};
+                        *(u32x4*)(orow + (size_t)m * 16 * D + bj * 128) = pack_row8(v0, v1); }
+            } else {
+                const float* xr = (r0 < TP ? xp + (size_t)r0 * D : xs + (size_t)(r0 - TP) * D) + colb; f32x4 xv[4][2][2];
+#pragma unroll
+                for (int m = 0; m < 4; ++m)
+#pragma unroll
+                    for (int bj = 0; bj < 2; ++bj) { xv[m][bj][0] = *(const f32x4*)(xr + (size_t)m * 16 * D + bj * 128); xv[m][bj][1] = *(const f32x4*)(xr + (size_t)m * 16 * D + bj * 128 + 4); }
+#pragma unroll
+                for (int m = 0; m < 4; ++m)
+#pragma unroll
+                    for (int bj = 0; bj < 2; ++bj) *(u32x4*)(orow + (size_t)m * 16 * D + bj * 128) = pack_row8(xv[m][bj][0] + gv[bj][0] * acc[ai][bj][m][0], xv[m][bj][1] + gv[bj][1] * acc[ai][bj][m][1]);
+            }
             __builtin_amdgcn_sched_barrier(0); }
     }
 };
@@ -453,16 +463,39 @@
             *(u32x2*)(H + (size_t)r * D + col) = o; }
     }
 }
-DI void phase_final_norm(float* y, const float* nw) {
+DI void phase_norm_mod_b(const bf16_t* xb, const float* nw, const float* mod, int sh_off, int sc_off, bf16_t* H) {
     const int tid = fresh_tid(), lane = tid & 63, wave = __builtin_amdgcn_readfirstlane(tid >> 6);
     const int gw = blockIdx.x * 8 + wave, NGW = gridDim.x * 8;
-    for (int r = gw; r < T; r += NGW) { float* yr = y + (size_t)r * D;
-        f32x4 v[4]; float s = 0.f;
-#pragma unroll
-        for (int j = 0; j < 4; ++j) { v[j] = *(const f32x4*)(yr + 4 * lane + 256 * j); s += (v[j][0] * v[j][0] + v[j][1] * v[j][1]) + (v[j][2] * v[j][2] + v[j][3] * v[j][3]); }
+    for (int r = gw; r < T; r += NGW) {
+        const bf16_t* xr = xb + (size_t)r * D; const float* mb = mod + (size_t)batch_of(r) * 6144;
+        float v[2][8]; float s = 0.f;
+#pragma unroll
+        for (int j = 0; j < 2; ++j) { const u32x4 x = *(const u32x4*)(xr + 8 * lane + 512 * j);
+#pragma unroll
+            for (int i = 0; i < 4; ++i) { v[j][2 * i] = bflo(x[i]); v[j][2 * i + 1] = bfhi(x[i]); s += v[j][2 * i] * v[j][2 * i] + v[j][2 * i + 1] * v[j][2 * i + 1]; } }
         const float rstd = __builtin_amdgcn_rsqf(wave_sum(s) * (1.f / D) + EPS);
 #pragma unroll
-        for (int j = 0; j < 4; ++j) { const int col = 4 * lane + 256 * j; *(f32x4*)(yr + col) = v[j] * rstd * *(const f32x4*)(nw + col); }
+        for (int j = 0; j < 2; ++j) { const int col = 8 * lane + 512 * j; f32x4 h[2];
+#pragma unroll
+            for (int q = 0; q < 2; ++q) { const f32x4 w = *(const f32x4*)(nw + col + 4 * q), sc = *(const f32x4*)(mb + sc_off + col + 4 * q), sh = *(const f32x4*)(mb + sh_off + col + 4 * q);
+                const f32x4 x = {v[j][4 * q], v[j][4 * q + 1], v[j][4 * q + 2], v[j][4 * q + 3]}; h[q] = x * rstd * w * (sc + 1.f) + sh; }
+            *(u32x4*)(H + (size_t)r * D + col) = pack_row8(h[0], h[1]); }
+    }
+}
+DI void phase_final_norm(const bf16_t* xb, float* y, const float* nw) {
+    const int tid = fresh_tid(), lane = tid & 63, wave = __builtin_amdgcn_readfirstlane(tid >> 6);
+    const int gw = blockIdx.x * 8 + wave, NGW = gridDim.x * 8;
+    for (int r = gw; r < T; r += NGW) { const bf16_t* xr = xb + (size_t)r * D; float* yr = y + (size_t)r * D;
+        float v[2][8]; float s = 0.f;
+#pragma unroll
+        for (int j = 0; j < 2; ++j) { const u32x4 x = *(const u32x4*)(xr + 8 * lane + 512 * j);
+#pragma unroll
+            for (int i = 0; i < 4; ++i) { v[j][2 * i] = bflo(x[i]); v[j][2 * i + 1] = bfhi(x[i]); s += v[j][2 * i] * v[j][2 * i] + v[j][2 * i + 1] * v[j][2 * i + 1]; } }
+        const float rstd = __builtin_amdgcn_rsqf(wave_sum(s) * (1.f / D) + EPS);
+#pragma unroll
+        for (int j = 0; j < 2; ++j) { const int col = 8 * lane + 512 * j;
+#pragma unroll
+            for (int q = 0; q < 2; ++q) { const f32x4 x = {v[j][4 * q], v[j][4 * q + 1], v[j][4 * q + 2], v[j][4 * q + 3]}; *(f32x4*)(yr + col + 4 * q) = x * rstd * *(const f32x4*)(nw + col + 4 * q); } }
     }
 }
 
@@ -491,22 +524,23 @@
 }
 
 DI void scan_prompt_item(const Params& p, int item, int lane) {
-    const int bh = item >> 6, vp = item & 63, b = bh >> 2, h = bh & 3, kg = lane & 31, v0 = 2 * vp + (lane >> 5);
-    const float* __restrict__ DEC = (const float*)(p.ws + WS_DEC) + (size_t)b * 256 * 512 + h * 128 + 4 * kg;
-    const bf16_t* __restrict__ U = (const bf16_t*)(p.ws + WS_U) + ((size_t)(b * 256 * 4 + h) * 128 + v0) * 128 + 4 * kg;
-    bf16_t* __restrict__ SST = (bf16_t*)(p.ws + WS_SST) + ((size_t)(b * 256 * 4 + h) * 128 + v0) * 128 + 4 * kg;
-    f32x4 S0 = {0.f, 0.f, 0.f, 0.f};
-    for (int n0 = 0; n0 < 256; n0 += 32) {
-        f32x4 d[32]; u32x2 u[32];
-#pragma unroll
-        for (int i = 0; i < 32; ++i) { d[i] = *(const f32x4*)(DEC + (size_t)(n0 + i) * 512); u[i] = *(const u32x2*)(U + (size_t)(n0 + i) * 4 * 128 * 128); }
-#pragma unroll
-        for (int i = 0; i < 32; ++i) { u32x2 s; s.x = pk2(S0[0], S0[1]); s.y = pk2(S0[2], S0[3]); *(u32x2*)(SST + (size_t)(n0 + i) * 4 * 128 * 128) = s;
-            S0[0] = d[i][0] * S0[0] + bflo(u[i].x); S0[1] = d[i][1] * S0[1] + bfhi(u[i].x); S0[2] = d[i][2] * S0[2] + bflo(u[i].y); S0[3] = d[i][3] * S0[3] + bfhi(u[i].y); }
+    const int bh = item >> 5, vq = item & 31, b = bh >> 2, h = bh & 3, kg = lane & 31, vv = lane >> 5;
+    const float* __restrict__ DEC = (const float*)(p.ws + WS_DEC); const bf16_t* __restrict__ U = (const bf16_t*)(p.ws + WS_U); bf16_t* __restrict__ SST = (bf16_t*)(p.ws + WS_SST);
+    f32x4 S0 = {0.f, 0.f, 0.f, 0.f}, S1 = {0.f, 0.f, 0.f, 0.f};
+    const int v0 = 4 * vq + vv, v1 = v0 + 2;
+#pragma unroll 16
+    for (int n = 0; n < 256; ++n) { const int c = b * 256 + n;
+        const f32x4 d = *(const f32x4*)(DEC + (size_t)c * 512 + h * 128 + 4 * kg);
+        const size_t o0 = ((size_t)(c * 4 + h) * 128 + v0) * 128 + 4 * kg, o1 = ((size_t)(c * 4 + h) * 128 + v1) * 128 + 4 * kg;
+        const u32x2 u0 = *(const u32x2*)(U + o0), u1 = *(const u32x2*)(U + o1);
+        u32x2 s; s.x = pk2(S0[0], S0[1]); s.y = pk2(S0[2], S0[3]); *(u32x2*)(SST + o0) = s;
+        s.x = pk2(S1[0], S1[1]); s.y = pk2(S1[2], S1[3]); *(u32x2*)(SST + o1) = s;
+        S0[0] = d[0] * S0[0] + bflo(u0.x); S0[1] = d[1] * S0[1] + bfhi(u0.x); S0[2] = d[2] * S0[2] + bflo(u0.y); S0[3] = d[3] * S0[3] + bfhi(u0.y);
+        S1[0] = d[0] * S1[0] + bflo(u1.x); S1[1] = d[1] * S1[1] + bfhi(u1.x); S1[2] = d[2] * S1[2] + bflo(u1.y); S1[3] = d[3] * S1[3] + bfhi(u1.y);
     }
     float* sp = p.out + OFF_SP + ((size_t)bh * 128 + 4 * kg) * 128;
 #pragma unroll
-    for (int i = 0; i < 4; ++i) sp[(size_t)i * 128 + v0] = S0[i];
+    for (int i = 0; i < 4; ++i) { sp[(size_t)i * 128 + v0] = S0[i]; sp[(size_t)i * 128 + v1] = S1[i]; }
 }
 DI void scan_sample_item(const Params& p, int item, int lane) {
     const int bh = item >> 5, vq = item & 31, bs = bh >> 2, h = bh & 3, kg = lane & 31, vv = lane >> 5, c = 512 + bs;
@@ -522,7 +556,6 @@
         so[v] = d[0] * S[0] + bflo(u.x); so[128 + v] = d[1] * S[1] + bfhi(u.x); so[256 + v] = d[2] * S[2] + bflo(u.y); so[384 + v] = d[3] * S[3] + bfhi(u.y); }
 }
 
-constexpr size_t WS_CKB = 492 * MiB, WS_CVB = 5 * MiB;
 DI void attn_item(const Params& p, int item, int lane, const LAS float* biasl, bf16_t* obase = nullptr, int opitch = 1024) {
     const int c = item >> 4, h = (item >> 1) & 7, qh = item & 1, l31 = lane & 31, hf = lane >> 5;
     bf16_t* qptr = (bf16_t*)(p.ws + WS_QOB) + (size_t)(c * 64 + qh * 32 + l31) * 1024 + 512 + h * 64;
@@ -533,51 +566,52 @@
     const bf16x8 id0 = ident_frag(0, l31, hf), id1 = ident_frag(1, l31, hf);
     const LAS float* bl = biasl + h * 192;
     f32x16 OT0 = zero16(), OT1 = zero16(); float mrun = -1e30f, lsum = 0.f;
-    int nchunk, db0; size_t own_first; const bf16_t *ck = KB, *cv = VB; int ncache = 0;
-    if (c < 512) { const int n = c & 255, j0 = n < 8 ? n : 8; nchunk = j0 + 1; db0 = 64 * j0 + 32 * qh; own_first = (size_t)(c - j0) * 64; }
-    else { nchunk = 9; ncache = 8; db0 = 512 + 32 * qh; own_first = (size_t)c * 64 - 512; ck = (const bf16_t*)(p.ws + WS_CKB) + (size_t)(c - 512) * 512 * 512 - own_first * 512; cv = (const bf16_t*)(p.ws + WS_CVB) + (size_t)(c - 512) * 512 * 512 - own_first * 512; }
-    const size_t lo = (size_t)l31 * 512 + h * 64 + 8 * hf;
-    u32x4 nk[2][4], nv[2][4];
-#define ATT_LOAD(jj_) do { const size_t ro_ = (own_first + 64 * (jj_)) * 512 + lo; const bf16_t* kb_ = ((jj_) < ncache ? ck : KB) + ro_; const bf16_t* vb_ = ((jj_) < ncache ? cv : VB) + ro_; \
-        _Pragma("unroll") for (int t = 0; t < 2; ++t) _Pragma("unroll") for (int ks = 0; ks < 4; ++ks) { nk[t][ks] = *(const u32x4*)(kb_ + t * 32 * 512 + 16 * ks); nv[t][ks] = *(const u32x4*)(vb_ + t * 32 * 512 + 16 * ks); } } while (0)
+    int ntile, ncache, db0; size_t krow_first;
+    if (c < 512) { const int n = c & 255, j0 = n < 8 ? n : 8; ntile = 2 * (j0 + 1); ncache = 0; db0 = 64 * j0 + 32 * qh; krow_first = (size_t)(c - j0) * 64; }
+    else { ntile = 18; ncache = 16; db0 = 512 + 32 * qh; krow_first = (size_t)c * 64 - 512; }
+    const int bs = c - 512;
+    u32x4 nk[4], nv[4], nk2[4], nv2[4];
+#define ATT_LOAD(i_) do { if ((i_) < ncache) { \
+            const float* kp_ = p.cache_k + ((size_t)(bs * 512 + 32 * (i_) + l31) * 8 + h) * 64 + 8 * hf; const float* vp_ = p.cache_v + ((size_t)(bs * 512 + 32 * (i_) + l31) * 8 + h) * 64 + 8 * hf; \
+            _Pragma("unroll") for (int ks = 0; ks < 4; ++ks) { nk[ks] = *(const u32x4*)(kp_ + 16 * ks); nk2[ks] = *(const u32x4*)(kp_ + 16 * ks + 4); nv[ks] = *(const u32x4*)(vp_ + 16 * ks); nv2[ks] = *(const u32x4*)(vp_ + 16 * ks + 4); } \
+        } else { const size_t ro_ = (krow_first + 32 * (i_) + l31) * 512 + h * 64 + 8 * hf; \
+            _Pragma("unroll") for (int ks = 0; ks < 4; ++ks) { nk[ks] = *(const u32x4*)(KB + ro_ + 16 * ks); nv[ks] = *(const u32x4*)(VB + ro_ + 16 * ks); } } } while (0)
     ATT_LOAD(0);
-    for (int jj = 0; jj < nchunk; ++jj) {
-        bf16x8 kf[2][4], vf[2][4];
-#pragma unroll
-        for (int t = 0; t < 2; ++t)
-#pragma unroll
-            for (int ks = 0; ks < 4; ++ks) { kf[t][ks] = __builtin_bit_cast(bf16x8, nk[t][ks]); vf[t][ks] = __builtin_bit_cast(bf16x8, nv[t][ks]); }
-        if (jj + 1 < nchunk) ATT_LOAD(jj + 1);
-        f32x16 sa = zero16(), sb = zero16();
-#pragma unroll
-        for (int ks = 0; ks < 4; ++ks) { sa = MFMA32(kf[0][ks], qf[ks], sa); sb = MFMA32(kf[1][ks], qf[ks], sb); }
-        const int dmin = db0 - 64 * jj - 63; float mt = -1e30f;
-        if (dmin >= 128) { const float bc = bl[191];
-#pragma unroll
-            for (int r = 0; r < 16; ++r) { sa[r] = sa[r] * (0.125f * LOG2E) + bc; sb[r] = sb[r] * (0.125f * LOG2E) + bc; mt = fmaxf(mt, fmaxf(sa[r], sb[r])); }
-        } else { const int dbase = db0 - 64 * jj + l31;
-#pragma unroll
-            for (int r = 0; r < 16; ++r) { int d0 = dbase - crow(r, hf), d1 = d0 - 32; d0 = d0 > 128 ? 128 : d0; d1 = d1 > 128 ? 128 : d1;
-                sa[r] = sa[r] * (0.125f * LOG2E) + bl[d0 + 63]; sb[r] = sb[r] * (0.125f * LOG2E) + bl[d1 + 63]; mt = fmaxf(mt, fmaxf(sa[r], sb[r])); }
+    for (int i = 0; i < ntile; ++i) {
+        bf16x8 kf[4], vf[2][2];
+        if (i < ncache) {
+#pragma unroll
+            for (int ks = 0; ks < 4; ++ks) { u32x4 w; const f32x4 a = __builtin_bit_cast(f32x4, nk[ks]), b = __builtin_bit_cast(f32x4, nk2[ks]), e = __builtin_bit_cast(f32x4, nv[ks]), f = __builtin_bit_cast(f32x4, nv2[ks]);
+                w.x = pk2(a[0], a[1]); w.y = pk2(a[2], a[3]); w.z = pk2(b[0], b[1]); w.w = pk2(b[2], b[3]); kf[ks] = __builtin_bit_cast(bf16x8, w);
+                w.x = pk2(e[0], e[1]); w.y = pk2(e[2], e[3]); w.z = pk2(f[0], f[1]); w.w = pk2(f[2], f[3]); vf[ks >> 1][ks & 1] = __builtin_bit_cast(bf16x8, w); }
+        } else {
+#pragma unroll
+            for (int ks = 0; ks < 4; ++ks) { kf[ks] = __builtin_bit_cast(bf16x8, nk[ks]); vf[ks >> 1][ks & 1] = __builtin_bit_cast(bf16x8, nv[ks]); }
+        }
+        if (i + 1 < ntile) ATT_LOAD(i + 1);
+        f32x16 st = zero16();
+#pragma unroll
+        for (int ks = 0; ks < 4; ++ks) st = MFMA32(kf[ks], qf[ks], st);
+        const int dbase = db0 - 32 * i + l31; float mt = -1e30f;
+        if (db0 - 32 * i - 31 >= 128) { const float bc = bl[191];
+#pragma unroll
+            for (int r = 0; r < 16; ++r) { const float s = st[r] * (0.125f * LOG2E) + bc; st[r] = s; mt = fmaxf(mt, s); }
+        } else {
+#pragma unroll
+            for (int r = 0; r < 16; ++r) { int dist = dbase - crow(r, hf); dist = dist > 128 ? 128 : dist; const float s = st[r] * (0.125f * LOG2E) + bl[dist + 63]; st[r] = s; mt = fmaxf(mt, s); }
         }
         mt = fmaxf(mt, __shfl_xor(mt, 32));
         const float mnew = fmaxf(mrun, mt), alpha = __builtin_amdgcn_exp2f(mrun - mnew); mrun = mnew;
         float ps = 0.f;
 #pragma unroll
-        for (int r = 0; r < 16; ++r) { sa[r] = __builtin_amdgcn_exp2f(sa[r] - mnew); sb[r] = __builtin_amdgcn_exp2f(sb[r] - mnew); ps += sa[r] + sb[r]; }
+        for (int r = 0; r < 16; ++r) { st[r] = __builtin_amdgcn_exp2f(st[r] - mnew); ps += st[r]; }
         lsum = lsum * alpha + ps;
 #pragma unroll
         for (int r = 0; r < 16; ++r) { OT0[r] *= alpha; OT1[r] *= alpha; }
-        const bf16x8 pa0 = pack8(sa, 0), pa1 = pack8(sa, 1), pb0 = pack8(sb, 0), pb1 = pack8(sb, 1);
-        f32x16 va0 = zero16(), va1 = zero16(), vb0 = zero16(), vb1 = zero16();
-        va0 = MFMA32(vf[0][0], id0, va0); vb0 = MFMA32(vf[1][0], id0, vb0); va1 = MFMA32(vf[0][2], id0, va1); vb1 = MFMA32(vf[1][2], id0, vb1);
-        va0 = MFMA32(vf[0][1], id1, va0); vb0 = MFMA32(vf[1][1], id1, vb0); va1 = MFMA32(vf[0][3], id1, va1); vb1 = MFMA32(vf[1][3], id1, vb1);
-        OT0 = MFMA32(pack8(va0, 0), pa0, OT0); OT1 = MFMA32(pack8(va1, 0), pa0, OT1);
-        OT0 = MFMA32(pack8(va0, 1), pa1, OT0); OT1 = MFMA32(pack8(va1, 1), pa1, OT1);
-        OT0 = MFMA32(pack8(vb0, 0), pb0, OT0); OT1 = MFMA32(pack8(vb1, 0), pb0, OT1);
-        OT0 = MFMA32(pack8(vb0, 1), pb1, OT0); OT1 = MFMA32(pack8(vb1, 1), pb1, OT1);
-    }
-#undef ATT_LOAD
+        const bf16x8 pf0 = pack8(st, 0), pf1 = pack8(st, 1);
+        { f32x16 vx = zero16(); vx = MFMA32(vf[0][0], id0, vx); vx = MFMA32(vf[0][1], id1, vx); OT0 = MFMA32(pack8(vx, 0), pf0, OT0); OT0 = MFMA32(pack8(vx, 1), pf1, OT0); }
+        { f32x16 vx = zero16(); vx = MFMA32(vf[1][0], id0, vx); vx = MFMA32(vf[1][1], id1, vx); OT1 = MFMA32(pack8(vx, 0), pf0, OT1); OT1 = MFMA32(pack8(vx, 1), pf1, OT1); }
+    }
     lsum += __shfl_xor(lsum, 32); const float inv = 1.f / lsum;
     if (obase) qptr = obase + (size_t)(c * 64 + qh * 32 + l31) * opitch + h * 64;
 #pragma unroll
@@ -742,59 +776,53 @@
 #endif
     }
     GRID_BAR();
+    { const int tid = fresh_tid(), lane = tid & 63, wave = __builtin_amdgcn_readfirstlane(tid >> 6);
+      for (int it = wave * G + bx; it < NCH * 32; it += 8 * G) hgrn_u_item(p, it, lane);
+#if PROBE_DUP == 3
+      for (int it = wave * G + bx; it < NCH * 32; it += 8 * G) hgrn_u_item(p, it, lane);
+#endif
+    }
+    GRID_BAR();
     {
         const int tid = fresh_tid(), lane = tid & 63, wave = __builtin_amdgcn_readfirstlane(tid >> 6);
         LAS float* biasl = (LAS float*)lds;
-        LAS unsigned* pullw = (LAS unsigned*)(lds + LDS_ST_OFF + 16);
-        const bool xaw = (G & 7) == 0;
-        const int att_x = bx & 7, att_ncu = xaw ? (G >> 3) : G, att_j = xaw ? (bx >> 3) : bx, att_n = xaw ? 68 * 16 : NCH * 16;
-        const int A_tot = (att_n - att_j + att_ncu - 1) / att_ncu, A3 = (A_tot * 12) / 34, A4 = (A_tot * 6) / 34, A5 = A_tot - A3 - A4;
-#define PULL(k_) do { int k__ = 0; if (lane == 0) k__ = (int)__hip_atomic_fetch_add(pullw, 1u, __ATOMIC_RELAXED, __HIP_MEMORY_SCOPE_WORKGROUP); k_ = __builtin_amdgcn_readfirstlane(k__); } while (0)
-#define ATT_RUN(a_) do { const int idx_ = att_j + att_ncu * (a_); if (idx_ < att_n) { int it_ = idx_; if (xaw) { const int cc_ = idx_ >> 4; it_ = (cc_ < 64 ? 64 * att_x + cc_ : 512 + 4 * att_x + (cc_ - 64)) * 16 + (idx_ & 15); } \
-            attn_item(p, it_, lane, biasl); } } while (0)
         for (int i = tid; i < 8 * 192; i += 512) biasl[i] = p.rel_bias[i] * LOG2E;
-        if (tid == 0) *pullw = 0u;
         __syncthreads();
-        { const int nU = (NCH * 32 - bx + G - 1) / G;
-          for (;;) { int k; PULL(k); const int kk = k / 6;
-              if (k % 6 == 5 && kk < A3) { ATT_RUN(kk); continue; }
-              const int u = k - (kk < A3 ? kk : A3);
-              if (u >= nU) { if (kk >= A3) break; continue; }
-              hgrn_u_item(p, bx + G * u, lane); } }
-        { bf16_t* CKB = (bf16_t*)(ws + WS_CKB); bf16_t* CVB = (bf16_t*)(ws + WS_CVB); constexpr int NV8 = 32 * 512 * 512 / 8;
-          for (int i = bx * 512 + tid; i < 2 * NV8; i += G * 512) { const bool isv = i >= NV8; const int e = (isv ? i - NV8 : i) * 8; const float* src = (isv ? p.cache_v : p.cache_k) + e;
-              const f32x4 a = *(const f32x4*)src, b = *(const f32x4*)(src + 4); *(u32x4*)((isv ? CVB : CKB) + e) = pack_row8(a, b); } }
+#if PROBE_DUP == 4
+        if (wave != 0) { const int gw = (wave - 1) * G + bx, NGW = 7 * G; for (int it = gw; it < NCH * 16; it += NGW) attn_item(p, it, lane, biasl, (bf16_t*)(ws + WS_SST), 512); }
         GRID_BAR();
-        if (tid == 0) *pullw = 0u;
-        __syncthreads();
-        if (wave < 2) { for (int it = wave * G + bx; it < 512; it += 2 * G) scan_prompt_item(p, it, lane); }
-        else { for (int it = (wave - 2) * G + bx; it < 4096; it += 6 * G) scan_sample_item(p, it, lane); }
-        for (;;) { int k; PULL(k); if (k >= A4) break; ATT_RUN(A3 + k); }
+#endif
+#if PROBE_DUP == 41
+        if (wave == 0) { for (int it = bx; it < 256; it += G) scan_prompt_item(p, it, lane); }
         GRID_BAR();
-        if (tid == 0) *pullw = 0u;
-        __syncthreads();
-        { const int nO = (NCH * 8 - bx + G - 1) / G;
-          for (;;) { int k; PULL(k); const int kk = k / 2;
-              if ((k & 1) && kk < A5) { ATT_RUN(A3 + A4 + kk); continue; }
-              const int u = k - (kk < A5 ? kk : A5);
-              if (u >= nO) { if (kk >= A5) break; continue; }
-              hgrn_out_item(p, bx + G * u, lane); } }
-#undef PULL
-#undef ATT_RUN
-    }
+#endif
+        if (wave == 0) { for (int it = bx; it < 256; it += G) scan_prompt_item(p, it, lane); }
+        else {
+            const int gw = (wave - 1) * G + bx, NGW = 7 * G;
+            for (int it = gw; it < 4096; it += NGW) scan_sample_item(p, it, lane);
+            for (int it = gw; it < NCH * 16; it += NGW) attn_item(p, it, lane, biasl);
+        }
+    }
+    GRID_BAR();
+    { const int tid = fresh_tid(), lane = tid & 63, wave = __builtin_amdgcn_readfirstlane(tid >> 6);
+#if PROBE_DUP == 5
+      for (int it = wave * G + bx; it < NCH * 8; it += 8 * G) hgrn_out_item(p, it, lane, (bf16_t*)(ws + WS_U));
+      GRID_BAR();
+#endif
+      for (int it = wave * G + bx; it < NCH * 8; it += 8 * G) hgrn_out_item(p, it, lane); }
     GRID_BAR();
     { pg8::Gemm g{(const bf16_t*)(ws + WS_QOB), (const bf16_t*)(ws + WS_WAB), T, 1024, 1024}; pg8::StaticOrder S; S.init(T, 1024, G, bx);
       EpiMerge E{(const bf16_t*)(p.out), (const bf16_t*)(p.out) + (size_t)T * 1024, (bf16_t*)(ws + WS_M)};
       pg8::gemm_phase<EpiMerge, pg8::StaticOrder, true, true>(lds, g, S, E); }
     GRID_BAR();
     { pg8::Gemm g{(const bf16_t*)(ws + WS_M), (const bf16_t*)(ws + WS_WO), T, 1024, 1024}; pg8::StaticOrder S; S.init(T, 1024, G, bx);
-      EpiRes E{p.x_prompt, p.x_sample, p.out, MOD + 2048}; pg8::gemm_phase<EpiRes, pg8::StaticOrder, true, true>(lds, g, S, E);
+      EpiRes<false> E{p.x_prompt, p.x_sample, nullptr, (bf16_t*)(ws + WS_X1B), MOD + 2048}; pg8::gemm_phase<EpiRes<false>, pg8::StaticOrder, true, true>(lds, g, S, E);
 #if PROBE_DUP == 7
-      GRID_BAR(); pg8::gemm_phase<EpiRes, pg8::StaticOrder, true, true>(lds, g, S, E);
-#endif
-    }
-    GRID_BAR();
-    phase_norm_mod(p.out, p.out + (size_t)TP * D, p.norm_ffn, MOD, 3072, 4096, H);
+      GRID_BAR(); pg8::gemm_phase<EpiRes<false>, pg8::StaticOrder, true, true>(lds, g, S, E);
+#endif
+    }
+    GRID_BAR();
+    phase_norm_mod_b((const bf16_t*)(ws + WS_X1B), p.norm_ffn, MOD, 3072, 4096, H);
     GRID_BAR();
     { pg8::Gemm g{H, (const bf16_t*)(ws + WS_WFI), T, INC, 1024}; pg8::StaticOrder S; S.init(T, INC, G, bx);
       EpiFfnIn E{(bf16_t*)(ws + WS_HID)}; pg8::gemm_phase<EpiFfnIn, pg8::StaticOrder, true, true>(lds, g, S, E);
@@ -804,15 +832,15 @@
     }
     GRID_BAR();
     { pg8::Gemm g{(const bf16_t*)(ws + WS_HID), (const bf16_t*)(ws + WS_WFO), T, 1024, FF}; pg8::StaticOrder S; S.init(T, 1024, G, bx);
-      EpiRes E{p.out, p.out + (size_t)TP * D, p.out, MOD + 5120}; pg8::gemm_phase<EpiRes, pg8::StaticOrder, true, true>(lds, g, S, E); }
-    GRID_BAR();
-    phase_final_norm(p.out, p.norm_final);
+      EpiRes<true> E{nullptr, nullptr, (const bf16_t*)(ws + WS_X1B), (bf16_t*)(ws + WS_X2B), MOD + 5120}; pg8::gemm_phase<EpiRes<true>, pg8::StaticOrder, true, true>(lds, g, S, E); }
+    GRID_BAR();
+    phase_final_norm((const bf16_t*)(ws + WS_X2B), p.out, p.norm_final);
 }
 
 extern "C" void kernel_launch(void* const* d_in, const int* in_sizes, int n_in, void* d_out, int out_size, void* d_ws, size_t ws_size, hipStream_t stream) {
     static int grid = 0;
     if (grid == 0) {
-        if (n_in != 21 || (size_t)out_size != OUT_TOTAL || ws_size < WS_END + 16 * MiB) { fprintf(stderr, "kernel_launch: unexpected sizes n_in %d out %d ws %zu\n", n_in, out_size, ws_size); grid = -1; return; }
+        if (n_in != 21 || (size_t)out_size != OUT_TOTAL || ws_size < WS_END) { fprintf(stderr, "kernel_launch: unexpected sizes n_in %d out %d ws %zu\n", n_in, out_size, ws_size); grid = -1; return; }
         int dev = 0, cus = 0, per = 0;
         (void)hipGetDevice(&dev); (void)hipDeviceGetAttribute(&cus, hipDeviceAttributeMultiprocessorCount, dev);
         (void)hipFuncSetAttribute((const void*)fwd_megakernel, hipFuncAttributeMaxDynamicSharedMemorySize, LDS_BYTES);
```

Result: faster. 1.893 ms (-4.3%).
